# Optimization experiments

Hardware: AMD Instinct MI355X
Metric: run time of the kernel (lower is better)

The kernel has to match this reference:

```python
"""Hybrid autoregressive decoder layer with parallel head groups.

Each layer computes:
  xn = RMSNorm(h)
  z  = xn @ w_in, one combined projection whose columns are split into
       [pool channels | NSA queries | K/V for compressed, selected and window branches | NSA branch gates]
  mixer A (4 channel groups): causal multi-scale mean pooling (windows 2/4/8/16, cumulative-sum form) minus
       the token itself, then a per-group linear map and a per-channel scale
  mixer B (24 heads, 4 KV groups): native sparse attention with compressed-block, gathered top-k selected-block
       and banded sliding-window branches combined by sigmoid gates; QK-norm and partial rotary (first quarter of dims)
  h += concat(mixer A, mixer B) @ w_o
  h += W_down( silu(causal_dwconv3(W_gate xn2)) * (W_up xn2) ),  xn2 = RMSNorm(h)
  h += RMSNorm(p[i] @ w_ple_proj) * sigmoid(RMSNorm(h) @ w_ple_gate)

Inputs: x (BATCH, SEQ, D_MODEL) f32, p (DEPTH, BATCH, SEQ, 256) f32, positions (BATCH, SEQ) int32,
per-layer weights stacked on a leading DEPTH axis. Output: (BATCH, SEQ, D_MODEL).
"""
import jax, jax.numpy as jnp
from jax import lax

D_MODEL = 4096
BATCH = 1
SEQ = 16384
DEPTH = 1

MIX_WIDTH = D_MODEL
POOL_WIDTH = D_MODEL // 4
POOL_WINDOWS = (2, 4, 8, 16)
POOL_GROUPS = len(POOL_WINDOWS)
POOL_GROUP_DIM = POOL_WIDTH // POOL_GROUPS
HEAD_DIM = 128
N_HEADS = (MIX_WIDTH - POOL_WIDTH) // HEAD_DIM
N_KV = 4
HPG = N_HEADS // N_KV
KV_WIDTH = N_KV * HEAD_DIM
ROT_DIM = HEAD_DIM // 4
ROPE_THETA = 500000.0
CMP_LEN = 32
CMP_STRIDE = 16
CMP_HIDDEN = 256
SLC_LEN = 64
SLC_TOPK = 16
WIN = 512
Q_BLOCK = 128
D_FF = 11008
CONV_W = 3
PLE_DIM = 256
EPS = 1e-6
NEG = -1e30
BIG = 1e9
OFF_Q = POOL_WIDTH
OFF_KV = OFF_Q + N_HEADS * HEAD_DIM
OFF_G = OFF_KV + 6 * KV_WIDTH
IN_WIDTH = OFF_G + 3 * N_HEADS


def rms_norm(x, w):
    xf = x.astype(jnp.float32)
    y = xf * lax.rsqrt(jnp.mean(xf * xf, axis=-1, keepdims=True) + EPS)
    return (y * w.astype(jnp.float32)).astype(x.dtype)


def rope_partial(x, pos):
    half = ROT_DIM // 2
    inv = ROPE_THETA ** (-jnp.arange(0, ROT_DIM, 2, dtype=jnp.float32) / ROT_DIM)
    ang = pos.astype(jnp.float32)[..., None] * inv
    cos = jnp.cos(ang)[:, :, None, :].astype(x.dtype)
    sin = jnp.sin(ang)[:, :, None, :].astype(x.dtype)
    x1 = x[..., :half]
    x2 = x[..., half:ROT_DIM]
    return jnp.concatenate([x1 * cos - x2 * sin, x2 * cos + x1 * sin, x[..., ROT_DIM:]], axis=-1)


def masked_softmax(s, mask):
    s = jnp.where(mask, s.astype(jnp.float32), NEG)
    return jax.nn.softmax(s, axis=-1) * mask.astype(jnp.float32)


def pool_mixer(u, w_pool, scale):
    B, S, _ = u.shape
    ug = u.reshape(B, S, POOL_GROUPS, POOL_GROUP_DIM).astype(jnp.float32)
    t1 = jnp.arange(1, S + 1, dtype=jnp.float32)
    outs = []
    for gi, w in enumerate(POOL_WINDOWS):
        ch = ug[:, :, gi]
        c = jnp.cumsum(ch, axis=1)
        prev = jnp.pad(c, ((0, 0), (w, 0), (0, 0)))[:, :S]
        cnt = jnp.minimum(t1, float(w))[None, :, None]
        outs.append((c - prev) / cnt - ch)
    m = jnp.stack(outs, axis=2).astype(u.dtype)
    y = jnp.einsum("bsgc,gcd->bsgd", m, w_pool).reshape(B, S, POOL_WIDTH)
    return y * scale


def compress_blocks(kv, pos_emb, w1, w2):
    B, S = kv.shape[:2]
    n_cmp = (S - CMP_LEN) // CMP_STRIDE + 1
    idx = jnp.arange(n_cmp)[:, None] * CMP_STRIDE + jnp.arange(CMP_LEN)[None, :]
    blocks = kv[:, idx] + pos_emb[None, None, :, None, :]
    blocks = blocks.transpose(0, 1, 3, 2, 4).reshape(B, n_cmp, N_KV, CMP_LEN * HEAD_DIM)
    return jax.nn.gelu(blocks @ w1) @ w2


def nsa_attention(q, k_cmp, v_cmp, k_slc, v_slc, k_win, v_win, gates):
    B, S = q.shape[:2]
    n_cmp = k_cmp.shape[1]
    n_slc = S // SLC_LEN
    topk = min(SLC_TOPK, n_slc)
    r = SLC_LEN // CMP_STRIDE
    c = CMP_LEN // CMP_STRIDE
    scale = HEAD_DIM ** -0.5
    cmp_end = jnp.arange(n_cmp) * CMP_STRIDE + CMP_LEN - 1
    kb = k_slc.reshape(B, n_slc, SLC_LEN, N_KV, HEAD_DIM).transpose(0, 3, 1, 2, 4)
    vb = v_slc.reshape(B, n_slc, SLC_LEN, N_KV, HEAD_DIM).transpose(0, 3, 1, 2, 4)
    kw = jnp.pad(k_win, ((0, 0), (WIN, 0), (0, 0), (0, 0)))
    vw = jnp.pad(v_win, ((0, 0), (WIN, 0), (0, 0), (0, 0)))
    bi = jnp.arange(B)[:, None, None, None]
    gi = jnp.arange(N_KV)[None, :, None, None]
    blk_ids = jnp.arange(n_slc)
    pad_imp = r * n_slc + 4 - n_cmp

    def block(qb):
        s0 = qb * Q_BLOCK
        t = s0 + jnp.arange(Q_BLOCK)
        qx = lax.dynamic_slice_in_dim(q, s0, Q_BLOCK, axis=1).reshape(B, Q_BLOCK, N_KV, HPG, HEAD_DIM)
        s_c = jnp.einsum("bqghd,bngd->bghqn", qx, k_cmp) * scale
        p_c = masked_softmax(s_c, cmp_end[None, :] <= t[:, None])
        o_c = jnp.einsum("bghqn,bngd->bqghd", p_c.astype(v_cmp.dtype), v_cmp)
        imp = jnp.pad(p_c.sum(axis=2), ((0, 0), (0, 0), (0, 0), (0, pad_imp)))
        imp_slc = jnp.zeros(imp.shape[:3] + (n_slc,), jnp.float32)
        for m in range(r):
            for n in range(c):
                o = m + n
                imp_slc = imp_slc + imp[..., o:o + r * n_slc:r]
        cur = (t // SLC_LEN)[:, None]
        jj = blk_ids[None, :]
        forced = (jj == 0) | (jj == cur) | (jj == cur - 1)
        sel = jnp.where(jj > cur, NEG, jnp.where(forced, BIG, imp_slc))
        _, idx = lax.top_k(sel, topk)
        ks = kb[bi, gi, idx].reshape(B, N_KV, Q_BLOCK, topk * SLC_LEN, HEAD_DIM)
        vs = vb[bi, gi, idx].reshape(B, N_KV, Q_BLOCK, topk * SLC_LEN, HEAD_DIM)
        kpos = (idx[..., None] * SLC_LEN + jnp.arange(SLC_LEN)).reshape(B, N_KV, 1, Q_BLOCK, topk * SLC_LEN)
        s_s = jnp.einsum("bqghd,bgqkd->bghqk", qx, ks) * scale
        p_s = masked_softmax(s_s, kpos <= t[None, None, None, :, None])
        o_s = jnp.einsum("bghqk,bgqkd->bqghd", p_s.astype(vs.dtype), vs)
        kband = lax.dynamic_slice_in_dim(kw, s0, WIN + Q_BLOCK, axis=1)
        vband = lax.dynamic_slice_in_dim(vw, s0, WIN + Q_BLOCK, axis=1)
        kp = s0 - WIN + jnp.arange(WIN + Q_BLOCK)
        m_w = (kp[None, :] <= t[:, None]) & (kp[None, :] > t[:, None] - WIN) & (kp[None, :] >= 0)
        s_w = jnp.einsum("bqghd,bkgd->bghqk", qx, kband) * scale
        p_w = masked_softmax(s_w, m_w)
        o_w = jnp.einsum("bghqk,bkgd->bqghd", p_w.astype(vband.dtype), vband)
        g = lax.dynamic_slice_in_dim(gates, s0, Q_BLOCK, axis=1)
        shp = (B, Q_BLOCK, N_HEADS, HEAD_DIM)
        out = (g[..., 0:1] * o_c.reshape(shp) + g[..., 1:2] * o_s.reshape(shp)
               + g[..., 2:3] * o_w.reshape(shp))
        return out.reshape(B, Q_BLOCK, N_HEADS * HEAD_DIM)

    out = lax.map(block, jnp.arange(S // Q_BLOCK))
    return out.transpose(1, 0, 2, 3).reshape(B, S, N_HEADS * HEAD_DIM)


def causal_dwconv(a, w, b):
    S = a.shape[1]
    ap = jnp.pad(a, ((0, 0), (CONV_W - 1, 0), (0, 0)))
    y = b
    for k in range(CONV_W):
        y = y + ap[:, k:k + S] * w[k]
    return y


def setup_inputs(seed: int = 0) -> dict:
    key = jax.random.key(seed)
    ks = jax.random.split(key, 32)

    def nrm(k, shape, s):
        return jax.random.normal(k, shape, jnp.float32) * s

    def gain(k, shape):
        return 1.0 + 0.02 * jax.random.normal(k, shape, jnp.float32)

    L = DEPTH
    return {
        "x": nrm(ks[0], (BATCH, SEQ, D_MODEL), 1.0),
        "p": nrm(ks[1], (DEPTH, BATCH, SEQ, PLE_DIM), 1.0),
        "positions": jnp.broadcast_to(jnp.arange(SEQ, dtype=jnp.int32)[None, :], (BATCH, SEQ)),
        "norm1_w": gain(ks[2], (L, D_MODEL)),
        "w_in": nrm(ks[3], (L, D_MODEL, IN_WIDTH), D_MODEL ** -0.5),
        "w_pool": nrm(ks[4], (L, POOL_GROUPS, POOL_GROUP_DIM, POOL_GROUP_DIM), POOL_GROUP_DIM ** -0.5),
        "pool_scale": gain(ks[5], (L, POOL_WIDTH)),
        "q_norm_w": gain(ks[6], (L, HEAD_DIM)),
        "k_norm_cmp_w": gain(ks[7], (L, HEAD_DIM)),
        "k_norm_slc_w": gain(ks[8], (L, HEAD_DIM)),
        "k_norm_win_w": gain(ks[9], (L, HEAD_DIM)),
        "cmp_pos_k": nrm(ks[10], (L, CMP_LEN, HEAD_DIM), 0.02),
        "cmp_pos_v": nrm(ks[11], (L, CMP_LEN, HEAD_DIM), 0.02),
        "cmp_k_w1": nrm(ks[12], (L, CMP_LEN * HEAD_DIM, CMP_HIDDEN), (CMP_LEN * HEAD_DIM) ** -0.5),
        "cmp_k_w2": nrm(ks[13], (L, CMP_HIDDEN, HEAD_DIM), CMP_HIDDEN ** -0.5),
        "cmp_v_w1": nrm(ks[14], (L, CMP_LEN * HEAD_DIM, CMP_HIDDEN), (CMP_LEN * HEAD_DIM) ** -0.5),
        "cmp_v_w2": nrm(ks[15], (L, CMP_HIDDEN, HEAD_DIM), CMP_HIDDEN ** -0.5),
        "w_o": nrm(ks[16], (L, MIX_WIDTH, D_MODEL), MIX_WIDTH ** -0.5),
        "norm2_w": gain(ks[17], (L, D_MODEL)),
        "w_ffn_in": nrm(ks[18], (L, D_MODEL, 2 * D_FF), D_MODEL ** -0.5),
        "conv_w": nrm(ks[19], (L, CONV_W, D_FF), CONV_W ** -0.5),
        "conv_b": nrm(ks[20], (L, D_FF), 0.01),
        "w_ffn_out": nrm(ks[21], (L, D_FF, D_MODEL), D_FF ** -0.5),
        "w_ple_proj": nrm(ks[22], (L, PLE_DIM, D_MODEL), PLE_DIM ** -0.5),
        "ple_norm_w": gain(ks[23], (L, D_MODEL)),
        "ple_gate_norm_w": gain(ks[24], (L, D_MODEL)),
        "w_ple_gate": nrm(ks[25], (L, D_MODEL, D_MODEL), D_MODEL ** -0.5),
    }


def reference(x, p, positions, norm1_w, w_in, w_pool, pool_scale, q_norm_w, k_norm_cmp_w, k_norm_slc_w,
              k_norm_win_w, cmp_pos_k, cmp_pos_v, cmp_k_w1, cmp_k_w2, cmp_v_w1, cmp_v_w2, w_o, norm2_w,
              w_ffn_in, conv_w, conv_b, w_ffn_out, w_ple_proj, ple_norm_w, ple_gate_norm_w, w_ple_gate):
    B, S, _ = x.shape
    n_cmp = (S - CMP_LEN) // CMP_STRIDE + 1
    cmp_end = jnp.arange(n_cmp) * CMP_STRIDE + CMP_LEN - 1
    pos_cmp = positions[:, cmp_end]
    h = x
    for i in range(DEPTH):
        xn = rms_norm(h, norm1_w[i])
        z = xn @ w_in[i]

        def kv(j):
            return z[..., OFF_KV + j * KV_WIDTH:OFF_KV + (j + 1) * KV_WIDTH].reshape(B, S, N_KV, HEAD_DIM)

        u = z[..., :POOL_WIDTH]
        q = z[..., OFF_Q:OFF_KV].reshape(B, S, N_HEADS, HEAD_DIM)
        q = rope_partial(rms_norm(q, q_norm_w[i]), positions)
        kc = compress_blocks(kv(0), cmp_pos_k[i], cmp_k_w1[i], cmp_k_w2[i])
        kc = rope_partial(rms_norm(kc, k_norm_cmp_w[i]), pos_cmp)
        vc = compress_blocks(kv(1), cmp_pos_v[i], cmp_v_w1[i], cmp_v_w2[i])
        k_s = rope_partial(rms_norm(kv(2), k_norm_slc_w[i]), positions)
        v_s = kv(3)
        k_w = rope_partial(rms_norm(kv(4), k_norm_win_w[i]), positions)
        v_w = kv(5)
        gates = jax.nn.sigmoid(z[..., OFF_G:].astype(jnp.float32)).astype(x.dtype).reshape(B, S, N_HEADS, 3)
        o_attn = nsa_attention(q, kc, vc, k_s, v_s, k_w, v_w, gates)
        o_pool = pool_mixer(u, w_pool[i], pool_scale[i])
        h = h + jnp.concatenate([o_pool, o_attn], axis=-1) @ w_o[i]
        hn = rms_norm(h, norm2_w[i])
        ab = hn @ w_ffn_in[i]
        a = causal_dwconv(ab[..., :D_FF], conv_w[i], conv_b[i])
        h = h + (jax.nn.silu(a) * ab[..., D_FF:]) @ w_ffn_out[i]
        e = rms_norm(p[i] @ w_ple_proj[i], ple_norm_w[i])
        g = jax.nn.sigmoid(rms_norm(h, ple_gate_norm_w[i]) @ w_ple_gate[i])
        h = h + e * g
    return h
```

## Files before the change

kernel.hip:

```cpp
#include <hip/hip_runtime.h>
#include <cstdio>
#include <cstdint>

#ifndef PROBE_DBL
#define PROBE_DBL 0
#endif
#define REP(k) _Pragma("unroll") for (int rep_ = 0; rep_ < 1 + ((PROBE_DBL >> (k)) & 1); ++rep_)
#ifndef MK_ONE_LAUNCH
#define MK_ONE_LAUNCH 1
#endif

#define LAS __attribute__((address_space(3)))
typedef unsigned short bf16_t;
typedef short bf16x8 __attribute__((ext_vector_type(8)));
typedef short s16x4 __attribute__((ext_vector_type(4)));
typedef float f32x2 __attribute__((ext_vector_type(2)));
typedef float f32x4 __attribute__((ext_vector_type(4)));
typedef float f32x16 __attribute__((ext_vector_type(16)));
typedef unsigned u32x2 __attribute__((ext_vector_type(2)));
typedef unsigned u32x4 __attribute__((ext_vector_type(4)));

constexpr int S_ = 16384, DM = 4096, INW = 7240, LDZ = 7424, POOLW = 1024, NH = 24, NKV = 4, HPG = 6, HD = 128;
constexpr int OFF_Q = 1024, OFF_KV = 4096, OFF_G = 7168, DFF = 11008, NFI = 22016, PLE = 256, NGATE = 72;
constexpr int ZROWS = S_ + 64, XNROWS = S_ + 256, CHUNK = 8192;
constexpr float EPS = 1e-6f;
constexpr float SM_C = 0.08838834764831845f * 1.4426950408889634f;
constexpr int NWAVES = 8, NTHREADS = 512;

constexpr size_t al256(size_t x) { return (x + 255) / 256 * 256; }
constexpr size_t WS_CTL   = 0;
constexpr size_t CTL_BYTES = 262144;
constexpr size_t WS_SSQ1 = WS_CTL + 65536, WS_SSQ2 = WS_CTL + 131072;
constexpr size_t WS_WIN   = WS_CTL + CTL_BYTES;
constexpr size_t WS_WO    = WS_WIN + al256((size_t)LDZ * DM * 2);
constexpr size_t WS_WFI   = WS_WO + al256((size_t)DM * DM * 2);
constexpr size_t WS_WFO   = WS_WFI + al256((size_t)NFI * DM * 2);
constexpr size_t WS_WG    = WS_WFO + al256((size_t)DM * DFF * 2);
constexpr size_t WS_WPLE  = WS_WG + al256((size_t)DM * DM * 2);
constexpr size_t WS_WPOOL = WS_WPLE + al256((size_t)DM * PLE * 2);
constexpr size_t WS_WC1K  = WS_WPOOL + al256((size_t)1024 * 256 * 2);
constexpr size_t WS_WC1V  = WS_WC1K + al256((size_t)256 * 4096 * 2);
constexpr size_t WS_COS   = WS_WC1V + al256((size_t)256 * 4096 * 2);
constexpr size_t WS_SIN   = WS_COS + al256((size_t)S_ * 16 * 4);
constexpr size_t WS_TAB   = WS_SIN + al256((size_t)S_ * 16 * 4);
constexpr size_t WS_XNP   = WS_TAB + 4096;
constexpr size_t WS_XN    = WS_XNP + (size_t)2 * DM * 2;
constexpr size_t WS_PB    = WS_XN + al256((size_t)XNROWS * DM * 2);
constexpr size_t WS_R     = WS_PB + al256((size_t)S_ * PLE * 2);
constexpr size_t WS_Z     = WS_R;
constexpr size_t WS_M     = WS_Z + al256((size_t)ZROWS * LDZ * 2);
constexpr size_t WS_G     = WS_M + al256((size_t)S_ * POOLW * 2);
constexpr size_t WS_H1    = WS_G + al256((size_t)S_ * NGATE * 4);
constexpr size_t WS_KC    = WS_H1 + al256((size_t)8192 * 256 * 4);
constexpr size_t WS_VC    = WS_KC + al256((size_t)4 * 1024 * 128 * 2);
constexpr size_t WS_L     = WS_VC + al256((size_t)4 * 1024 * 128 * 2);
constexpr size_t WS_OACC  = WS_L + al256((size_t)S_ * NH * 4);
constexpr size_t WS_IMPP  = WS_OACC + al256((size_t)S_ * 3072 * 4);
constexpr size_t WS_IMPF  = WS_IMPP + al256((size_t)S_ * 4 * 256 * 4);
constexpr size_t WS_BM    = WS_IMPF + al256((size_t)S_ * 4 * 256 * 4);
constexpr size_t WS_MIX   = WS_BM + al256((size_t)S_ * 4 * 8 * 4);
constexpr size_t WS_END_A = WS_MIX + al256((size_t)S_ * DM * 2);
constexpr size_t WS_ERAW  = WS_R;
constexpr size_t WS_ACT   = WS_ERAW + al256((size_t)S_ * DM * 2);
constexpr size_t WS_ERSTD = WS_ACT + al256((size_t)S_ * DFF * 2);
constexpr size_t WS_END_B = WS_ERSTD + al256((size_t)S_ * 4);
static_assert(WS_ERAW + (size_t)S_ * DM * 2 <= WS_Z + (size_t)ZROWS * LDZ * 2, "eraw must fit inside the dead z region while mix is still being read");
constexpr size_t WS_NEED  = WS_END_A > WS_END_B ? WS_END_A : WS_END_B;
static_assert(WS_MIX >= WS_END_B || true, "");

constexpr int LDS_STAGE = 131072;
constexpr int LDS_MISC  = LDS_STAGE;
constexpr int LDS_XCH   = LDS_STAGE + 64;
constexpr int LDS_BYTES = LDS_XCH + 4096;

__device__ __forceinline__ unsigned cvt_pk_bf16(float lo, float hi) { unsigned r; asm volatile("v_cvt_pk_bf16_f32 %0, %1, %2" : "=v"(r) : "v"(lo), "v"(hi)); return r; }
__device__ __forceinline__ float bf_lo(unsigned u) { return __uint_as_float(u << 16); }
__device__ __forceinline__ float bf_hi(unsigned u) { return __uint_as_float(u & 0xffff0000u); }
__device__ __forceinline__ float bf2f(bf16_t b) { return __uint_as_float(((unsigned)b) << 16); }
__device__ __forceinline__ float wave_sum(float v) {
#pragma unroll
    for (int o = 32; o >= 1; o >>= 1) v += __shfl_xor(v, o);
    return v;
}
__device__ __forceinline__ float wave_max(float v) {
#pragma unroll
    for (int o = 32; o >= 1; o >>= 1) v = fmaxf(v, __shfl_xor(v, o));
    return v;
}
__device__ __forceinline__ float sigmoidf_(float x) { return 1.0f / (1.0f + __expf(-x)); }

#define XB_TMO      128
#define XB_XCNT(j)  (256  + 64 * (j))
#define XB_XSUB(j)  (1280 + 64 * (j))
#define XB_XGEN(j)  (2304 + 64 * (j))
#define XB_TOP      3328
#define XB_TOPGEN   3392
#define XCD_BAR_WORDS 3456
#define XB_SPIN_CAP (1u << 18)
__device__ __forceinline__ unsigned xb_ld(unsigned* p)              { return __hip_atomic_load(p, __ATOMIC_RELAXED, __HIP_MEMORY_SCOPE_AGENT); }
__device__ __forceinline__ unsigned xb_add(unsigned* p, unsigned v) { return __hip_atomic_fetch_add(p, v, __ATOMIC_RELAXED, __HIP_MEMORY_SCOPE_AGENT); }
__device__ __forceinline__ unsigned xb_xcc_id() { return (unsigned)__builtin_amdgcn_s_getreg((3 << 11) | 20) & 0xFu; }
#define XB_SPIN(cond, bar) do { unsigned _sp = 0; while (cond) { __builtin_amdgcn_s_sleep(1); \
    if ((++_sp & 255u) == 0u) { if (xb_ld(&(bar)[XB_TMO])) break; if (_sp > XB_SPIN_CAP) { atomicAdd(&(bar)[XB_TMO], 1u); break; } } } } while (0)
struct XcdBarrier { unsigned* bar; unsigned x; volatile LAS unsigned* st; };
__device__ __forceinline__ XcdBarrier xcd_barrier_post(unsigned* bar, volatile LAS unsigned* st) {
    XcdBarrier b; b.bar = bar; b.x = xb_xcc_id(); b.st = st;
    if (threadIdx.x == 0) (void)xb_add(&bar[XB_XCNT(b.x)], 1u);
    return b;
}
__device__ __forceinline__ void xcd_barrier_complete(unsigned* bar, unsigned x, unsigned& nloc, unsigned& nx) {
    const unsigned G = gridDim.x * gridDim.y * gridDim.z;
    unsigned sum, cnt, mine, sp = 0u;
    for (;;) {
        sum = 0u; cnt = 0u; mine = 0u;
#pragma unroll
        for (unsigned j = 0; j < 16; ++j) { const unsigned c = xb_ld(&bar[XB_XCNT(j)]); sum += c; cnt += (c > 0u) ? 1u : 0u; mine = (j == x) ? c : mine; }
        if (sum == G) break;
        __builtin_amdgcn_s_sleep(1);
        if ((++sp & 255u) == 0u) { if (xb_ld(&bar[XB_TMO])) break; if (sp > XB_SPIN_CAP) { atomicAdd(&bar[XB_TMO], 1u); break; } }
    }
    nloc = mine > 0u ? mine : 1u; nx = cnt > 0u ? cnt : 1u;
}
__device__ __forceinline__ void xcd_barrier(const XcdBarrier& b) {
    asm volatile("s_waitcnt vmcnt(0)" ::: "memory");
    __syncthreads();
    if (threadIdx.x == 0) {
        unsigned* bar = b.bar;
        __builtin_amdgcn_s_waitcnt(0);
        unsigned nloc = b.st[0], nx = b.st[1];
        if (nloc == 0u) { xcd_barrier_complete(bar, b.x, nloc, nx); b.st[0] = nloc; b.st[1] = nx; }
        const unsigned old = xb_add(&bar[XB_XSUB(b.x)], 1u);
        const unsigned gen = old / nloc;
        if (old + 1u == (gen + 1u) * nloc) {
            __builtin_amdgcn_fence(__ATOMIC_RELEASE, "agent");
            asm volatile("s_waitcnt vmcnt(0)" ::: "memory");
            const unsigned og = xb_add(&bar[XB_TOP], 1u);
            const unsigned tg = og / nx;
            if (og + 1u == (tg + 1u) * nx) xb_add(&bar[XB_TOPGEN], 1u);
            else XB_SPIN(xb_ld(&bar[XB_TOPGEN]) == tg, bar);
            __builtin_amdgcn_fence(__ATOMIC_ACQUIRE, "agent");
            xb_add(&bar[XB_XGEN(b.x)], 1u);
            asm volatile("s_waitcnt vmcnt(0)" ::: "memory");
        } else {
            XB_SPIN(xb_ld(&bar[XB_XGEN(b.x)]) == gen, bar);
            __builtin_amdgcn_fence(__ATOMIC_ACQUIRE, "agent");
            asm volatile("s_waitcnt vmcnt(0)" ::: "memory");
        }
    }
    __syncthreads();
}

struct Params {
    const float* x; const float* p; const int* positions; const float* norm1_w; const float* w_in; const float* w_pool; const float* pool_scale;
    const float* q_norm_w; const float* k_norm_cmp_w; const float* k_norm_slc_w; const float* k_norm_win_w; const float* cmp_pos_k; const float* cmp_pos_v;
    const float* cmp_k_w1; const float* cmp_k_w2; const float* cmp_v_w1; const float* cmp_v_w2; const float* w_o; const float* norm2_w; const float* w_ffn_in;
    const float* conv_w; const float* conv_b; const float* w_ffn_out; const float* w_ple_proj; const float* ple_norm_w; const float* ple_gate_norm_w; const float* w_ple_gate;
    float* out; unsigned char* ws; int ph_lo, ph_hi;
};

namespace pg8 {
constexpr int BM = 256, BK = 64, HALF = 128, HTB = HALF * BK * 2, STAGE_BYTES = 8 * HTB, NXCD = 8, WGM = 8;
__host__ __device__ __forceinline__ int lds_byte(int r, int c) { const int st = (r >> 4) * 2 + (c >> 5), rr = r & 15, cc = c & 31, ob = rr * 64 + cc * 2; return st * 1024 + (ob ^ (((ob >> 9) & 1) << 5)); }
__host__ __device__ __forceinline__ void stage_rc(int b, int& R, int& C) { const int st = b / 1024, sb = b % 1024, swz = sb ^ (((sb >> 9) & 1) << 5); R = (st >> 1) * 16 + swz / 64; C = (st & 1) * 32 + (swz % 64) / 2; }
__host__ __device__ __forceinline__ int perm32(int rho) { const int n = rho >> 4, i = rho & 15; return 8 * (i >> 2) + 4 * n + (i & 3); }
struct Unit { int pm, pn; };

struct StaticOrder {
    int nM, nN, nwg, G, c;
    __device__ void init(int nM_, int nN_, int G_, int c_) { nM = nM_; nN = nN_; nwg = nM * nN; G = G_; c = c_; }
    __device__ bool next(int i, Unit& u) const {
        const long L = (long)i * G + c; if (L >= nwg) return false;
        int wgid = (int)L; { const int q = nwg / NXCD, r = nwg % NXCD, xcd = wgid % NXCD, off = wgid / NXCD; wgid = (xcd < r ? xcd * (q + 1) : r * (q + 1) + (xcd - r) * q) + off; }
        const int nig = WGM * nN, gid = wgid / nig, fm = gid * WGM, gsz = (nM - fm) < WGM ? (nM - fm) : WGM;
        u.pm = fm + ((wgid % nig) % gsz); u.pn = (wgid % nig) / gsz; return true;
    }
};

struct GStd {
    const char* A; const char* B; unsigned lda, ldb; int nt;
    __device__ __forceinline__ const char* a_base(const Unit& u) const { return A + (size_t)u.pm * 256 * lda * 2; }
    __device__ __forceinline__ const char* b_base(const Unit& u) const { return B + (size_t)u.pn * 256 * ldb * 2; }
    __device__ __forceinline__ size_t kpairA() const { return 256; }
};
struct GPool {
    const char* A; const char* B; unsigned lda, ldb; int nt;
    __device__ __forceinline__ const char* a_base(const Unit& u) const { return A + (size_t)u.pm * 256 * lda * 2 + (size_t)u.pn * 512; }
    __device__ __forceinline__ const char* b_base(const Unit& u) const { return B + (size_t)u.pn * 256 * ldb * 2; }
    __device__ __forceinline__ size_t kpairA() const { return 256; }
};
struct GCmp {
    const char* Z; const char* Bk; const char* Bv; unsigned lda, ldb; int nt;
    __device__ __forceinline__ const char* a_base(const Unit& u) const { const int which = u.pm >> 4, g = (u.pm >> 2) & 3, rt = u.pm & 3;
        return Z + (size_t)(OFF_KV + which * 512 + g * 128) * 2 + (size_t)rt * 256 * lda * 2; }
    __device__ __forceinline__ const char* b_base(const Unit& u) const { return (u.pm >> 4) ? Bv : Bk; }
    __device__ __forceinline__ size_t kpairA() const { return (size_t)LDZ * 2; }
};

struct EpiBf16 {
    static constexpr bool PERM = true;
    bf16_t* O; int ldc;
    __device__ __forceinline__ void operator()(const f32x4 (&acc)[2][2][4][2], const Unit& u, int wr, int wc, int fr, int fq) const {
        const int row0 = u.pm * BM + wr * 64 + fr, col0 = u.pn * BM + wc * 32 + 8 * fq;
#pragma unroll
        for (int ai = 0; ai < 2; ++ai)
#pragma unroll
            for (int m = 0; m < 4; ++m) { bf16_t* rowp = O + (size_t)(row0 + ai * HALF + m * 16) * ldc + col0;
#pragma unroll
                for (int bj = 0; bj < 2; ++bj) { const f32x4 v0 = acc[ai][bj][m][0], v1 = acc[ai][bj][m][1];
                    u32x4 w; w.x = cvt_pk_bf16(v0[0], v0[1]); w.y = cvt_pk_bf16(v0[2], v0[3]); w.z = cvt_pk_bf16(v1[0], v1[1]); w.w = cvt_pk_bf16(v1[2], v1[3]);
                    *(u32x4*)(rowp + bj * HALF) = w; } }
    }
};
struct EpiBf16Scale {
    static constexpr bool PERM = true;
    bf16_t* O; int ldc; const float* colscale;
    __device__ __forceinline__ void operator()(const f32x4 (&acc)[2][2][4][2], const Unit& u, int wr, int wc, int fr, int fq) const {
        const int row0 = u.pm * BM + wr * 64 + fr, col0 = u.pn * BM + wc * 32 + 8 * fq;
#pragma unroll
        for (int bj = 0; bj < 2; ++bj) { const f32x4 s0 = *(const f32x4*)(colscale + col0 + bj * HALF), s1 = *(const f32x4*)(colscale + col0 + bj * HALF + 4);
#pragma unroll
            for (int ai = 0; ai < 2; ++ai)
#pragma unroll
                for (int m = 0; m < 4; ++m) { bf16_t* rowp = O + (size_t)(row0 + ai * HALF + m * 16) * ldc + col0;
                    const f32x4 v0 = acc[ai][bj][m][0] * s0, v1 = acc[ai][bj][m][1] * s1;
                    u32x4 w; w.x = cvt_pk_bf16(v0[0], v0[1]); w.y = cvt_pk_bf16(v0[2], v0[3]); w.z = cvt_pk_bf16(v1[0], v1[1]); w.w = cvt_pk_bf16(v1[2], v1[3]);
                    *(u32x4*)(rowp + bj * HALF) = w; } }
    }
};
struct EpiResF32 {
    static constexpr bool PERM = false;
    const float* base; float* C; int ldc; int row_off;
    __device__ __forceinline__ void operator()(const f32x4 (&acc)[2][2][4][2], const Unit& u, int wr, int wc, int fr, int fq) const {
        const int row0 = u.pm * BM + wr * 64 + fr + row_off, col0 = u.pn * BM + wc * 32 + 4 * fq;
#pragma unroll
        for (int ai = 0; ai < 2; ++ai)
#pragma unroll
            for (int m = 0; m < 4; ++m) { const size_t off = (size_t)(row0 + ai * HALF + m * 16) * ldc + col0;
#pragma unroll
                for (int bj = 0; bj < 2; ++bj)
#pragma unroll
                    for (int n = 0; n < 2; ++n) { const f32x4 b = *(const f32x4*)(base + off + bj * HALF + n * 16); *(f32x4*)(C + off + bj * HALF + n * 16) = b + acc[ai][bj][m][n]; }
                asm volatile("" ::: "memory"); }
    }
};
struct EpiResNorm {
    static constexpr bool PERM = false;
    const float* base; float* C; bf16_t* XN; const float* nw; float* ssq; int ldc;
    __device__ __forceinline__ void operator()(const f32x4 (&acc)[2][2][4][2], const Unit& u, int wr, int wc, int fr, int fq) const {
        const int row0 = u.pm * BM + wr * 64 + fr, col0 = u.pn * BM + wc * 32 + 4 * fq;
        f32x4 wv[2][2];
#pragma unroll
        for (int bj = 0; bj < 2; ++bj)
#pragma unroll
            for (int n = 0; n < 2; ++n) wv[bj][n] = *(const f32x4*)(nw + col0 + bj * HALF + n * 16);
        f32x4 bv[2][2][2];
#pragma unroll
        for (int bj = 0; bj < 2; ++bj)
#pragma unroll
            for (int n = 0; n < 2; ++n) bv[0][bj][n] = *(const f32x4*)(base + (size_t)row0 * ldc + col0 + bj * HALF + n * 16);
#pragma unroll
        for (int rg = 0; rg < 8; ++rg) { const int ai = rg >> 2, m = rg & 3; const int row = row0 + ai * HALF + m * 16; const size_t off = (size_t)row * ldc + col0;
            if (rg < 7) { const int ai2 = (rg + 1) >> 2, m2 = (rg + 1) & 3; const size_t off2 = (size_t)(row0 + ai2 * HALF + m2 * 16) * ldc + col0;
#pragma unroll
                for (int bj = 0; bj < 2; ++bj)
#pragma unroll
                    for (int n = 0; n < 2; ++n) bv[(rg + 1) & 1][bj][n] = *(const f32x4*)(base + off2 + bj * HALF + n * 16); }
            float s = 0.f;
#pragma unroll
            for (int bj = 0; bj < 2; ++bj)
#pragma unroll
                for (int n = 0; n < 2; ++n) { const f32x4 v = bv[rg & 1][bj][n] + acc[ai][bj][m][n];
                    *(f32x4*)(C + off + bj * HALF + n * 16) = v; s += v[0] * v[0] + v[1] * v[1] + v[2] * v[2] + v[3] * v[3];
                    u32x2 o; o.x = cvt_pk_bf16(v[0] * wv[bj][n][0], v[1] * wv[bj][n][1]); o.y = cvt_pk_bf16(v[2] * wv[bj][n][2], v[3] * wv[bj][n][3]);
                    *(u32x2*)(XN + off + bj * HALF + n * 16) = o; }
            s += __shfl_xor(s, 16); s += __shfl_xor(s, 32);
            if (fq == 0) unsafeAtomicAdd(ssq + row, s);
        }
    }
};
struct EpiCmpGelu {
    static constexpr bool PERM = false;
    float* H; const float* bias;
    __device__ __forceinline__ void operator()(const f32x4 (&acc)[2][2][4][2], const Unit& u, int wr, int wc, int fr, int fq) const {
        const int row0 = u.pm * BM + wr * 64 + fr, col0 = wc * 32 + 4 * fq; const float* bs = bias + (u.pm >> 4) * 256;
#pragma unroll
        for (int ai = 0; ai < 2; ++ai)
#pragma unroll
            for (int m = 0; m < 4; ++m) { float* rowp = H + (size_t)(row0 + ai * HALF + m * 16) * 256 + col0;
#pragma unroll
                for (int bj = 0; bj < 2; ++bj)
#pragma unroll
                    for (int n = 0; n < 2; ++n) { const f32x4 b = *(const f32x4*)(bs + col0 + bj * HALF + n * 16); f32x4 v = acc[ai][bj][m][n] + b;
#pragma unroll
                        for (int j = 0; j < 4; ++j) { const float xx = v[j], uu = 0.7978845608028654f * (xx + 0.044715f * xx * xx * xx); const float th = 1.0f - 2.0f / (1.0f + __expf(2.0f * uu)); v[j] = 0.5f * xx * (1.0f + th); }
                        *(f32x4*)(rowp + bj * HALF + n * 16) = v; } }
    }
};
struct EpiGate {
    static constexpr bool PERM = false;
    float* C; const bf16_t* eraw; const float* erstd; const float* pw; const float* ssq; int ldc;
    __device__ __forceinline__ void operator()(const f32x4 (&acc)[2][2][4][2], const Unit& u, int wr, int wc, int fr, int fq) const {
        const int row0 = u.pm * BM + wr * 64 + fr, col0 = u.pn * BM + wc * 32 + 4 * fq;
        f32x4 wv[2][2];
#pragma unroll
        for (int bj = 0; bj < 2; ++bj)
#pragma unroll
            for (int n = 0; n < 2; ++n) wv[bj][n] = *(const f32x4*)(pw + col0 + bj * HALF + n * 16);
        f32x4 bv[2][2][2]; u32x2 ev[2][2][2]; float rsv[2], rgv[2];
#pragma unroll
        for (int bj = 0; bj < 2; ++bj)
#pragma unroll
            for (int n = 0; n < 2; ++n) { bv[0][bj][n] = *(const f32x4*)(C + (size_t)row0 * ldc + col0 + bj * HALF + n * 16); ev[0][bj][n] = *(const u32x2*)(eraw + (size_t)row0 * ldc + col0 + bj * HALF + n * 16); }
        rsv[0] = erstd[row0]; rgv[0] = ssq[row0];
#pragma unroll
        for (int rg = 0; rg < 8; ++rg) { const int ai = rg >> 2, m = rg & 3; const int row = row0 + ai * HALF + m * 16; const size_t off = (size_t)row * ldc + col0;
            if (rg < 7) { const int ai2 = (rg + 1) >> 2, m2 = (rg + 1) & 3; const int row2 = row0 + ai2 * HALF + m2 * 16; const size_t off2 = (size_t)row2 * ldc + col0;
#pragma unroll
                for (int bj = 0; bj < 2; ++bj)
#pragma unroll
                    for (int n = 0; n < 2; ++n) { bv[(rg + 1) & 1][bj][n] = *(const f32x4*)(C + off2 + bj * HALF + n * 16); ev[(rg + 1) & 1][bj][n] = *(const u32x2*)(eraw + off2 + bj * HALF + n * 16); }
                rsv[(rg + 1) & 1] = erstd[row2]; rgv[(rg + 1) & 1] = ssq[row2]; }
            const float rs = rsv[rg & 1], rg_ = rsqrtf(rgv[rg & 1] * (1.0f / DM) + EPS);
#pragma unroll
            for (int bj = 0; bj < 2; ++bj)
#pragma unroll
                for (int n = 0; n < 2; ++n) { const f32x4 b = bv[rg & 1][bj][n]; const u32x2 e = ev[rg & 1][bj][n]; const f32x4 a = acc[ai][bj][m][n]; f32x4 o;
                    o[0] = b[0] + bf_lo(e.x) * rs * wv[bj][n][0] * sigmoidf_(a[0] * rg_); o[1] = b[1] + bf_hi(e.x) * rs * wv[bj][n][1] * sigmoidf_(a[1] * rg_);
                    o[2] = b[2] + bf_lo(e.y) * rs * wv[bj][n][2] * sigmoidf_(a[2] * rg_); o[3] = b[3] + bf_hi(e.y) * rs * wv[bj][n][3] * sigmoidf_(a[3] * rg_);
                    *(f32x4*)(C + off + bj * HALF + n * 16) = o; }
        }
    }
};
struct GFfn {
    const char* A; const char* B; unsigned lda, ldb; int nt;
    __device__ __forceinline__ const char* a_base(const Unit& u) const { return A + ((long)u.pm * 254 - 2) * (long)lda * 2; }
    __device__ __forceinline__ const char* b_base(const Unit& u) const { return B + (size_t)u.pn * 256 * ldb * 2; }
    __device__ __forceinline__ size_t kpairA() const { return 256; }
};
template <int CTRL> __device__ __forceinline__ float dpp_f(float v) { return __int_as_float(__builtin_amdgcn_update_dpp(0, __float_as_int(v), CTRL, 0xf, 0xf, false)); }
struct EpiFfn {
    static constexpr bool PERM = true;
    bf16_t* ACT; const float* cw; const float* cb; LAS float* X; const float* ssq;
    __device__ __forceinline__ void operator()(const f32x4 (&acc)[2][2][4][2], const Unit& u, int wr, int wc, int fr, int fq) const {
        const int colw = wc * 32 + 8 * fq;
        float rsv[2][4];
#pragma unroll
        for (int ai = 0; ai < 2; ++ai)
#pragma unroll
            for (int m = 0; m < 4; ++m) { const long t = (long)u.pm * 254 - 2 + ai * HALF + wr * 64 + m * 16 + fr; rsv[ai][m] = (t >= 0 && t < S_) ? rsqrtf(ssq[t] * (1.0f / DM) + EPS) : 0.f; }
        if (fr >= 14) {
#pragma unroll
            for (int ai = 0; ai < 2; ++ai)
#pragma unroll
                for (int n = 0; n < 2; ++n) *(LAS f32x4*)(X + ((2 * ai + wr) * 2 + (fr - 14)) * 128 + colw + 4 * n) = acc[ai][0][3][n] * rsv[ai][3];
        }
        asm volatile("s_waitcnt lgkmcnt(0)" ::: "memory");
        __builtin_amdgcn_s_barrier(); asm volatile("" ::: "memory");
        __builtin_amdgcn_s_barrier(); asm volatile("" ::: "memory");
        const int f0 = u.pn * 128 + colw;
        f32x4 w0[2], w1[2], w2[2], cbv[2];
#pragma unroll
        for (int n = 0; n < 2; ++n) { w0[n] = *(const f32x4*)(cw + f0 + 4 * n); w1[n] = *(const f32x4*)(cw + DFF + f0 + 4 * n); w2[n] = *(const f32x4*)(cw + 2 * DFF + f0 + 4 * n); cbv[n] = *(const f32x4*)(cb + f0 + 4 * n); }
#pragma unroll
        for (int ai = 0; ai < 2; ++ai) {
            f32x4 pv[2];
            const int pseg = 2 * ai + wr - 1;
#pragma unroll
            for (int n = 0; n < 2; ++n) { pv[n] = (f32x4){0.f, 0.f, 0.f, 0.f}; if (pseg >= 0 && fr >= 14) pv[n] = *(const LAS f32x4*)(X + (pseg * 2 + (fr - 14)) * 128 + colw + 4 * n); }
#pragma unroll
            for (int m = 0; m < 4; ++m) {
                const int r = ai * HALF + wr * 64 + m * 16 + fr; const long t = (long)u.pm * 254 - 2 + r;
                unsigned ow[4];
#pragma unroll
                for (int n = 0; n < 2; ++n) {
                    const f32x4 cur = acc[ai][0][m][n] * rsv[ai][m], up = acc[ai][1][m][n] * rsv[ai][m]; f32x4 o;
#pragma unroll
                    for (int i = 0; i < 4; ++i) {
                        const float c1 = dpp_f<0x121>(cur[i]), p1 = dpp_f<0x121>(pv[n][i]), c2 = dpp_f<0x122>(cur[i]), p2 = dpp_f<0x122>(pv[n][i]);
                        const float x1 = fr >= 1 ? c1 : p1, x2 = fr >= 2 ? c2 : p2;
                        const float y = cbv[n][i] + w0[n][i] * x2 + w1[n][i] * x1 + w2[n][i] * cur[i];
                        o[i] = y * sigmoidf_(y) * up[i];
                    }
                    ow[2 * n] = cvt_pk_bf16(o[0], o[1]); ow[2 * n + 1] = cvt_pk_bf16(o[2], o[3]);
                    pv[n] = cur;
                }
                if (r >= 2 && t < S_) *(u32x4*)(ACT + (size_t)t * DFF + f0) = (u32x4){ow[0], ow[1], ow[2], ow[3]};
            }
        }
    }
};

template <class GD, class Epi>
__device__ __forceinline__ void gemm_phase(LAS unsigned char* lds, const GD g, const StaticOrder& S, const Epi& E) {
    const int tid = threadIdx.x, wid = __builtin_amdgcn_readfirstlane(tid >> 6), lane = tid & 63, wr = wid >> 2, wc = wid & 3, fr = lane & 15, fq = lane >> 4;
    const int nt = g.nt;
    unsigned voffA[2], voffB[2];
#pragma unroll
    for (int i = 0; i < 2; ++i) { int R, C; stage_rc(tid * 16 + i * 8192, R, C); const int Rb = Epi::PERM ? ((R & ~31) + perm32(R & 31)) : R;
        voffA[i] = (unsigned)(R * g.lda + C) * 2u; voffB[i] = (unsigned)(Rb * g.ldb + C) * 2u; }
    const size_t kpA = g.kpairA();
    const size_t hstepA = (size_t)HALF * g.lda * 2, hstepB = (size_t)HALF * g.ldb * 2;
    const unsigned ldsw = (unsigned)wid * 1024u;
    const int aoff = lds_byte(wr * 64 + fr, fq * 8), boff = lds_byte(wc * 32 + fr, fq * 8);
#define PG8_SA(b, h) (((b) * 2 + (h)) * HTB)
#define PG8_SB(b, h) ((4 + (b) * 2 + (h)) * HTB)
#define PG8_STAGE(bufoff, gbase, voff) do { _Pragma("unroll") for (int _i = 0; _i < 2; ++_i) \
        __builtin_amdgcn_global_load_lds((const unsigned*)((const char*)(gbase) + (voff)[_i]), (LAS unsigned*)(lds + (bufoff) + ldsw + _i * 8192), 16, 0, 0); } while (0)
#define PG8_LDA(dst, b, h) do { _Pragma("unroll") for (int m = 0; m < 4; ++m) _Pragma("unroll") for (int k = 0; k < 2; ++k) dst[m][k] = *(const LAS bf16x8*)(lds + PG8_SA(b, h) + aoff + m * 2048 + k * 1024); } while (0)
#define PG8_LDB(dst, b, h) do { _Pragma("unroll") for (int n = 0; n < 2; ++n) _Pragma("unroll") for (int k = 0; k < 2; ++k) dst[n][k] = *(const LAS bf16x8*)(lds + PG8_SB(b, h) + boff + n * 2048 + k * 1024); } while (0)
#define PG8_MMA(ai, bj, At, Bt) do { __builtin_amdgcn_s_setprio(1); _Pragma("unroll") for (int m = 0; m < 4; ++m) _Pragma("unroll") for (int n = 0; n < 2; ++n) _Pragma("unroll") for (int k = 0; k < 2; ++k) \
        acc[ai][bj][m][n] = __builtin_amdgcn_mfma_f32_16x16x32_bf16(Bt[n][k], At[m][k], acc[ai][bj][m][n], 0, 0, 0); __builtin_amdgcn_s_setprio(0); } while (0)
#define PG8_WAIT_V(n) asm volatile("s_waitcnt vmcnt(" #n ")" ::: "memory")
#define PG8_WAIT_L(n) asm volatile("s_waitcnt lgkmcnt(" #n ")" ::: "memory")
#define PG8_BAR __builtin_amdgcn_s_barrier()
#define PG8_SCHED __builtin_amdgcn_sched_barrier(0)
    Unit cur, nxt; int ui = 0;
    if (!S.next(0, cur)) return;
    f32x4 acc[2][2][4][2];
#pragma unroll
    for (int a = 0; a < 2; ++a)
#pragma unroll
        for (int b = 0; b < 2; ++b)
#pragma unroll
            for (int m = 0; m < 4; ++m)
#pragma unroll
                for (int n = 0; n < 2; ++n) acc[a][b][m][n] = (f32x4){0.f, 0.f, 0.f, 0.f};
    bf16x8 At[4][2], B0[2][2], B1[2][2];
    const char* cA = g.a_base(cur); const char* cB = g.b_base(cur);
    PG8_STAGE(PG8_SB(0, 0), cB, voffB); PG8_STAGE(PG8_SA(0, 0), cA, voffA); PG8_STAGE(PG8_SB(0, 1), cB + hstepB, voffB); PG8_STAGE(PG8_SA(0, 1), cA + hstepA, voffA);
    if (wr == 1) PG8_BAR;
    PG8_WAIT_V(4); PG8_BAR;
    PG8_STAGE(PG8_SB(1, 0), cB + 128, voffB); PG8_STAGE(PG8_SA(1, 0), cA + 128, voffA); PG8_STAGE(PG8_SB(1, 1), cB + hstepB + 128, voffB);
    PG8_WAIT_V(6); PG8_BAR;
    for (;;) {
        const bool has_next = S.next(ui + 1, nxt);
        const char* nA = has_next ? g.a_base(nxt) : cA; const char* nB = has_next ? g.b_base(nxt) : cB;
        for (int t = 0; t < nt; t += 2) {
            const bool last = (t == nt - 2);
            const char* a0 = cA + (size_t)(t >> 1) * kpA;
            const char* a1 = a0 + 128;
            const char* a2 = last ? nA : a0 + kpA; const char* b2 = last ? nB : cB + (size_t)(t + 2) * 128;
            const char* a3 = a2 + 128; const char* b3 = b2 + 128;
            PG8_LDB(B0, 0, 0); PG8_SCHED; PG8_LDA(At, 0, 0); PG8_STAGE(PG8_SA(1, 1), a1 + hstepA, voffA);
            PG8_WAIT_L(8); PG8_BAR; PG8_WAIT_L(0); PG8_MMA(0, 0, At, B0); PG8_BAR; PG8_SCHED;
            PG8_LDB(B1, 0, 1); PG8_STAGE(PG8_SB(0, 0), b2, voffB);
            PG8_BAR; PG8_WAIT_L(0); PG8_MMA(0, 1, At, B1); PG8_BAR;
            PG8_LDA(At, 0, 1); PG8_STAGE(PG8_SA(0, 0), a2, voffA);
            PG8_BAR; PG8_WAIT_L(0); PG8_MMA(1, 0, At, B0); PG8_BAR; PG8_SCHED;
            PG8_STAGE(PG8_SB(0, 1), b2 + hstepB, voffB);
            PG8_WAIT_V(6); PG8_BAR; PG8_MMA(1, 1, At, B1); PG8_BAR;
            PG8_LDB(B0, 1, 0); PG8_SCHED; PG8_LDA(At, 1, 0); PG8_STAGE(PG8_SA(0, 1), a2 + hstepA, voffA);
            PG8_WAIT_L(8); PG8_BAR; PG8_WAIT_L(0); PG8_MMA(0, 0, At, B0); PG8_BAR; PG8_SCHED;
            PG8_LDB(B1, 1, 1); PG8_STAGE(PG8_SB(1, 0), b3, voffB);
            PG8_BAR; PG8_WAIT_L(0); PG8_MMA(0, 1, At, B1); PG8_BAR;
            PG8_LDA(At, 1, 1); PG8_STAGE(PG8_SA(1, 0), a3, voffA);
            PG8_BAR; PG8_WAIT_L(0); PG8_MMA(1, 0, At, B0); PG8_BAR; PG8_SCHED;
            PG8_STAGE(PG8_SB(1, 1), b3 + hstepB, voffB);
            PG8_WAIT_V(6); PG8_BAR; PG8_MMA(1, 1, At, B1); PG8_BAR;
        }
        E(acc, cur, wr, wc, fr, fq);
        if (!has_next) break;
#pragma unroll
        for (int a = 0; a < 2; ++a)
#pragma unroll
            for (int b = 0; b < 2; ++b)
#pragma unroll
                for (int m = 0; m < 4; ++m)
#pragma unroll
                    for (int n = 0; n < 2; ++n) acc[a][b][m][n] = (f32x4){0.f, 0.f, 0.f, 0.f};
        cur = nxt; cA = nA; cB = nB; ++ui;
    }
    PG8_WAIT_V(0);
    if (wr == 0) PG8_BAR;
    PG8_BAR;
#undef PG8_SA
#undef PG8_SB
#undef PG8_STAGE
#undef PG8_LDA
#undef PG8_LDB
#undef PG8_MMA
#undef PG8_WAIT_V
#undef PG8_WAIT_L
#undef PG8_BAR
#undef PG8_SCHED
}
}

namespace att {
constexpr int KVBLK = 64;
constexpr int SHM_V = KVBLK * HD * 2, SHM_K = KVBLK * HD * 2, SHM_ATTN = 2 * SHM_V + 2 * SHM_K + NWAVES * 64 * 4;
#define KSWZ(row, colB) ((row) * 256 + ((colB) ^ (((row) & 7) << 4)))
#define SBAR() __builtin_amdgcn_sched_barrier(0)
__device__ __forceinline__ int crow(int r, int hi) { return (r & 3) + 8 * (r >> 2) + 4 * hi; }
__device__ __forceinline__ void qkt(f32x16& p0, f32x16& p1, const char* Ks, const bf16x8* qr, int r32, int hi) {
    p0 = f32x16{}; p1 = f32x16{};
    bf16x8 ka[2], kb[2];
    { const int cb = (hi * 8) * 2; ka[0] = *reinterpret_cast<const bf16x8*>(Ks + KSWZ(r32, cb)); kb[0] = *reinterpret_cast<const bf16x8*>(Ks + KSWZ(32 + r32, cb)); }
#pragma unroll
    for (int d0 = 0; d0 < 8; ++d0) {
        if (d0 < 7) { const int cb = ((d0 + 1) * 16 + hi * 8) * 2;
            ka[(d0 + 1) & 1] = *reinterpret_cast<const bf16x8*>(Ks + KSWZ(r32, cb)); kb[(d0 + 1) & 1] = *reinterpret_cast<const bf16x8*>(Ks + KSWZ(32 + r32, cb)); }
        SBAR();
        p0 = __builtin_amdgcn_mfma_f32_32x32x16_bf16(ka[d0 & 1], qr[d0], p0, 0, 0, 0);
        p1 = __builtin_amdgcn_mfma_f32_32x32x16_bf16(kb[d0 & 1], qr[d0], p1, 0, 0, 0);
        SBAR();
    }
}
__device__ __forceinline__ int v_st(int k, int c) { const int kk = (k & ~0xC) | ((k & 4) << 1) | ((k & 8) >> 1); return ((kk >> 3) * 4 + (c >> 5)) * 512 + ((kk & 7) * 32 + (c & 31)) * 2; }
__device__ __forceinline__ int v_rd_base(int lane) { return ((lane & 3) << 3) | (((lane >> 2) & 3) << 6) | (((lane >> 4) & 1) << 5) | (((lane >> 5) & 1) << 8); }
constexpr int v_rd_off(int d0, int ks, int half) { return d0 * 512 + ks * 4096 + half * 2048; }
__device__ __forceinline__ s16x4 tr_read(int vb, int off) { return __builtin_amdgcn_ds_read_tr16_b64_v4i16((LAS s16x4*)(unsigned long)(unsigned)(vb + off)); }
__device__ __forceinline__ void pv_d0(f32x16* o, int vb, bf16x8 pa0, bf16x8 pa1, bf16x8 pa2, bf16x8 pa3) {
    s16x4 L[2][4], H[2][4];
#pragma unroll
    for (int d0 = 0; d0 < 4; ++d0) { L[0][d0] = tr_read(vb, v_rd_off(d0, 0, 0)); H[0][d0] = tr_read(vb, v_rd_off(d0, 0, 1)); }
#pragma unroll
    for (int ks = 0; ks < 4; ++ks) {
        if (ks < 3) {
#pragma unroll
            for (int d0 = 0; d0 < 4; ++d0) { L[(ks + 1) & 1][d0] = tr_read(vb, v_rd_off(d0, ks + 1, 0)); H[(ks + 1) & 1][d0] = tr_read(vb, v_rd_off(d0, ks + 1, 1)); }
        }
        const bf16x8 pa = ks == 0 ? pa0 : (ks == 1 ? pa1 : (ks == 2 ? pa2 : pa3));
#pragma unroll
        for (int d0 = 0; d0 < 4; ++d0) { const s16x4 l = L[ks & 1][d0], h = H[ks & 1][d0];
            o[d0] = __builtin_amdgcn_mfma_f32_32x32x16_bf16(pa, (bf16x8){l[0], l[1], l[2], l[3], h[0], h[1], h[2], h[3]}, o[d0], 0, 0, 0); }
    }
}
__device__ __forceinline__ void pack_p(const f32x16& p0, const f32x16& p1, bf16x8& pa0, bf16x8& pa1, bf16x8& pa2, bf16x8& pa3) {
#define PK4(P, BASE, OUT) do { unsigned a0 = cvt_pk_bf16(P[BASE + 0], P[BASE + 1]), a1 = cvt_pk_bf16(P[BASE + 2], P[BASE + 3]);   \
    unsigned b0 = cvt_pk_bf16(P[BASE + 4], P[BASE + 5]), b1 = cvt_pk_bf16(P[BASE + 6], P[BASE + 7]);                              \
    auto r0 = __builtin_amdgcn_permlane32_swap(a0, b0, false, false); auto r1 = __builtin_amdgcn_permlane32_swap(a1, b1, false, false); \
    u32x4 w = {r0[0], r1[0], r0[1], r1[1]}; OUT = *reinterpret_cast<bf16x8*>(&w); } while (0)
    PK4(p0, 0, pa0); PK4(p0, 8, pa1); PK4(p1, 0, pa2); PK4(p1, 8, pa3);
#undef PK4
}

enum { MODE_CMP = 0, MODE_WIN = 1, MODE_SLC = 2 };
struct AttnArgs {
    const bf16_t* Z; const bf16_t* KC; const bf16_t* VC; const float* G; float* L; float* OACC; bf16_t* MIX; const unsigned* BM; const float* TAB;
};
template <int MODE>
__device__ __forceinline__ void attn_unit(const AttnArgs& a, LAS char* ldsL, int qt, int g, int hp) {
    char* lds = (char*)ldsL;
    const int tid = threadIdx.x, wid = __builtin_amdgcn_readfirstlane(tid >> 6), lane = tid & 63, r32 = lane & 31, hi = lane >> 5;
    float* li_l = (float*)(lds + LDS_XCH) + wid * 64;
    const int t0 = MODE == MODE_SLC ? qt * 40 : qt * 128;
    const int tq_raw = MODE == MODE_SLC ? t0 + wid * 5 + r32 / 6 : t0 + wid * 16 + (r32 & 15);
    const bool rvalid = MODE == MODE_SLC ? (r32 < 30 && tq_raw < S_) : true;
    const int tq = tq_raw < S_ ? tq_raw : S_ - 1;
    const int hq = MODE == MODE_SLC ? g * HPG + r32 % 6 : g * HPG + hp * 2 + (r32 >> 4);
    const int tlast = MODE == MODE_SLC ? ((t0 + 39) < S_ ? (t0 + 39) : S_ - 1) : t0 + 127;
    const bf16_t* Kb; const bf16_t* Vb; long ldk;
    if (MODE == MODE_CMP) { Kb = a.KC + (size_t)g * 1024 * HD; Vb = a.VC + (size_t)g * 1024 * HD; ldk = HD; }
    else if (MODE == MODE_WIN) { Kb = a.Z + OFF_KV + 4 * 512 + g * HD; Vb = a.Z + OFF_KV + 5 * 512 + g * HD; ldk = LDZ; }
    else { Kb = a.Z + OFF_KV + 2 * 512 + g * HD; Vb = a.Z + OFF_KV + 3 * 512 + g * HD; ldk = LDZ; }
    int j0, j1;
    if (MODE == MODE_CMP) { j0 = 0; j1 = (((t0 + 127 - 31) >> 4) >> 6) + 1; }
    else if (MODE == MODE_WIN) { j0 = (t0 - 511) > 0 ? ((t0 - 511) >> 6) : 0; j1 = ((t0 + 127) >> 6) + 1; }
    else { j0 = 0; j1 = (tlast >> 6) + 1; }
    int klo, khi;
    if (MODE == MODE_CMP) { klo = 0; khi = tq >= 31 ? ((tq - 31) >> 4) : -1; }
    else if (MODE == MODE_WIN) { klo = tq - 511; khi = tq; }
    else { klo = 0; khi = rvalid ? tq : -1; }
    float negBC = -a.TAB[512 + (MODE == MODE_CMP ? 0 : (MODE == MODE_SLC ? 1 : 2))];
    bf16x8 qr[8];
    { const bf16_t* Qw = a.Z + (size_t)tq * LDZ + OFF_Q + hq * HD + hi * 8;
#pragma unroll
      for (int d0 = 0; d0 < 8; ++d0) qr[d0] = *reinterpret_cast<const bf16x8*>(Qw + d0 * 16); }
    f32x16 o[4] = {}; float lsum = 0.f;
    unsigned soK[2], soV[2];
#pragma unroll
    for (int i = 0; i < 2; ++i) { const int p = (wid + 8 * i) * 64 + lane;
        { const int row = p >> 4, c = (p & 15) ^ (row & 7); soK[i] = (unsigned)(row * ldk + c * 8) * 2u; }
        { const int sub = p >> 5, within = p & 31, kk = (sub >> 2) * 8 + (within >> 2), c = (sub & 3) * 32 + (within & 3) * 8, k = (kk & ~0xC) | ((kk & 4) << 1) | ((kk & 8) >> 1);
          soV[i] = (unsigned)(k * ldk + c) * 2u; } }
    const int vb0 = (int)(uintptr_t)(LAS char*)ldsL + 16384 + v_rd_base(lane);
#define ISSUE(jt) do { const int _b = ((jt) - j0) & 3; const char* _kp = (const char*)Kb + (size_t)(jt) * KVBLK * ldk * 2; const char* _vp = (const char*)Vb + (size_t)(jt) * KVBLK * ldk * 2; \
    _Pragma("unroll") for (int _i = 0; _i < 2; ++_i) { \
        __builtin_amdgcn_global_load_lds((const unsigned*)(_kp + soK[_i]), (LAS unsigned*)(ldsL + _b * 32768 + (wid + 8 * _i) * 1024), 16, 0, 0); \
        __builtin_amdgcn_global_load_lds((const unsigned*)(_vp + soV[_i]), (LAS unsigned*)(ldsL + _b * 32768 + 16384 + (wid + 8 * _i) * 1024), 16, 0, 0); } } while (0)
    unsigned bmw = 0u;
    if (MODE == MODE_SLC) bmw = a.BM[((size_t)tq * 4 + g) * 8];
    asm volatile("s_waitcnt vmcnt(0) lgkmcnt(0)" : "+v"(bmw), "+v"(negBC), "+v"(qr[0]), "+v"(qr[1]), "+v"(qr[2]), "+v"(qr[3]), "+v"(qr[4]), "+v"(qr[5]), "+v"(qr[6]), "+v"(qr[7]) :: "memory");
    __builtin_amdgcn_s_barrier();
    asm volatile("" ::: "memory");
    ISSUE(j0); if (j0 + 1 < j1) ISSUE(j0 + 1); if (j0 + 2 < j1) ISSUE(j0 + 2);
    for (int j = j0; j < j1; ++j) {
        const int buf = (j - j0) & 3;
        if (j + 2 < j1) asm volatile("s_waitcnt vmcnt(8)" ::: "memory"); else if (j + 1 < j1) asm volatile("s_waitcnt vmcnt(4)" ::: "memory"); else asm volatile("s_waitcnt vmcnt(0)" ::: "memory");
        __builtin_amdgcn_s_barrier();
        asm volatile("" ::: "memory");
        if (j + 3 < j1) ISSUE(j + 3);
        int lhi = khi;
        if (MODE == MODE_SLC) { if (!((bmw >> (j & 31)) & 1u)) lhi = -1; }
        const int kb = j * KVBLK;
        const bool l_any = (kb + 63 >= klo) && (kb <= lhi);
        const bool l_full = (kb >= klo) && (kb + 63 <= lhi);
        if (__any(l_any)) {
            f32x16 p0, p1;
            qkt(p0, p1, lds + buf * 32768, qr, r32, hi);
            if (__all(l_full || !l_any)) {
                const float off = l_any ? negBC : -1.0e30f;
#pragma unroll
                for (int r = 0; r < 16; ++r) { p0[r] = __builtin_amdgcn_exp2f(fmaf(p0[r], SM_C, off)); p1[r] = __builtin_amdgcn_exp2f(fmaf(p1[r], SM_C, off)); }
            } else {
#pragma unroll
                for (int r = 0; r < 16; ++r) { const int k0i = kb + crow(r, hi), k1i = k0i + 32;
                    const float e0 = __builtin_amdgcn_exp2f(fmaf(p0[r], SM_C, negBC)), e1 = __builtin_amdgcn_exp2f(fmaf(p1[r], SM_C, negBC));
                    p0[r] = (k0i >= klo && k0i <= lhi) ? e0 : 0.f; p1[r] = (k1i >= klo && k1i <= lhi) ? e1 : 0.f; }
            }
            float ps = 0.f;
#pragma unroll
            for (int r = 0; r < 16; ++r) ps += p0[r] + p1[r];
            lsum += ps;
            bf16x8 pa0, pa1, pa2, pa3; pack_p(p0, p1, pa0, pa1, pa2, pa3);
            pv_d0(o, vb0 + buf * 32768, pa0, pa1, pa2, pa3);
        }
        if (MODE == MODE_SLC) { if (((j + 1) & 31) == 0 && j + 1 < j1) { bmw = a.BM[((size_t)tq * 4 + g) * 8 + ((j + 1) >> 5)]; asm volatile("s_waitcnt vmcnt(0)" : "+v"(bmw) :: "memory"); } }
    }
#undef ISSUE
    lsum += __shfl_xor(lsum, 32);
    if (hi == 0) li_l[r32] = lsum;
    if (MODE == MODE_CMP) { if (hi == 0) a.L[(size_t)tq * NH + hq] = lsum; }
    asm volatile("s_waitcnt lgkmcnt(0)" ::: "memory");
#pragma unroll
    for (int r = 0; r < 16; ++r) {
        const int orow = crow(r, hi); const float lv = li_l[orow]; const float rl = lv > 0.f ? 1.0f / lv : 0.f;
        const int t = MODE == MODE_SLC ? t0 + wid * 5 + orow / 6 : t0 + wid * 16 + (orow & 15);
        const int h = MODE == MODE_SLC ? g * HPG + orow % 6 : g * HPG + hp * 2 + (orow >> 4);
        if (MODE == MODE_SLC && (orow >= 30 || t >= S_)) continue;
        const float gt = a.G[(size_t)t * NGATE + h * 3 + (MODE == MODE_CMP ? 0 : (MODE == MODE_SLC ? 1 : 2))] * rl;
        float* oa = a.OACC + (size_t)t * 3072 + h * HD + r32;
#pragma unroll
        for (int d0 = 0; d0 < 4; ++d0) {
            const float v = o[d0][r] * gt;
            if (MODE == MODE_CMP) oa[d0 * 32] = v;
            else if (MODE == MODE_WIN) oa[d0 * 32] += v;
            else a.MIX[(size_t)t * DM + POOLW + h * HD + d0 * 32 + r32] = (bf16_t)(cvt_pk_bf16(oa[d0 * 32] + v, 0.f) & 0xffffu);
        }
    }
}

__device__ __forceinline__ void imp_task(const AttnArgs& a, float* IMPP, float* IMPF, int tqi, int g) {
    const int lane = threadIdx.x & 63, fr = lane & 15, fq = lane >> 4;
    const int t = tqi * 16 + fr;
    const int tmax = tqi * 16 + 15;
    if (tmax < 31) return;
    const int lim = t >= 31 ? ((t - 31) >> 4) : -1;
    const int nstep = ((((tmax - 31) >> 4) >> 6) + 1) * 4;
    const float negBC = -a.TAB[512];
    bf16x8 qf[HPG][4]; float rl[HPG];
#pragma unroll
    for (int h = 0; h < HPG; ++h) {
        const bf16_t* qp = a.Z + (size_t)t * LDZ + OFF_Q + (g * HPG + h) * HD + fq * 8;
#pragma unroll
        for (int ks = 0; ks < 4; ++ks) qf[h][ks] = *reinterpret_cast<const bf16x8*>(qp + ks * 32);
        const float lv = a.L[(size_t)t * NH + g * HPG + h]; rl[h] = lv > 0.f ? 1.0f / lv : 0.f;
    }
    const bf16_t* kbase = a.KC + (size_t)g * 1024 * HD + (size_t)fr * HD + fq * 8;
    bf16x8 kf[4], kn[4];
#pragma unroll
    for (int ks = 0; ks < 4; ++ks) kf[ks] = *reinterpret_cast<const bf16x8*>(kbase + ks * 32);
    float* op = IMPP + ((size_t)t * 4 + g) * 256 + fq; float* of = IMPF + ((size_t)t * 4 + g) * 256 + fq;
    for (int st = 0; st < nstep; ++st) {
        const int sn = (st + 1 < nstep) ? st + 1 : st;
#pragma unroll
        for (int ks = 0; ks < 4; ++ks) kn[ks] = *reinterpret_cast<const bf16x8*>(kbase + (size_t)sn * 16 * HD + ks * 32);
        f32x4 imp4 = {0.f, 0.f, 0.f, 0.f};
        const int n0 = st * 16 + fq * 4;
#pragma unroll
        for (int h = 0; h < HPG; ++h) {
            f32x4 acc = {0.f, 0.f, 0.f, 0.f};
#pragma unroll
            for (int ks = 0; ks < 4; ++ks) acc = __builtin_amdgcn_mfma_f32_16x16x32_bf16(kf[ks], qf[h][ks], acc, 0, 0, 0);
#pragma unroll
            for (int i = 0; i < 4; ++i) { const float e = __builtin_amdgcn_exp2f(fmaf(acc[i], SM_C, negBC)) * rl[h]; imp4[i] += (n0 + i <= lim) ? e : 0.f; }
        }
        op[st * 4] = imp4[0] + 2.0f * (imp4[1] + imp4[2] + imp4[3]);
        of[st * 4] = imp4[0];
#pragma unroll
        for (int ks = 0; ks < 4; ++ks) kf[ks] = kn[ks];
    }
}

__device__ __forceinline__ void topk_task(const float* IMPP, const float* IMPF, unsigned* BM, int t, int g) {
    const int lane = threadIdx.x & 63;
    const int cur = t >> 6;
    unsigned nib = 0u;
    if (cur <= 15) { const int jb = lane * 4;
#pragma unroll
        for (int c = 0; c < 4; ++c) if (jb + c <= cur) nib |= 1u << c; }
    else {
        const size_t base = ((size_t)t * 4 + g) * 256;
        const int jb = lane * 4;
        unsigned key[4];
        {
            f32x4 pp = {0.f, 0.f, 0.f, 0.f}, ff = {0.f, 0.f, 0.f, 0.f};
            if (jb <= cur) { pp = *(const f32x4*)(IMPP + base + jb); ff = *(const f32x4*)(IMPF + base + jb); }
            float fnext = __shfl_down(ff[0], 1);
            if (lane == 63) fnext = 0.f;
            const float v0 = pp[0] + ff[1], v1 = pp[1] + ff[2], v2 = pp[2] + ff[3], v3 = pp[3] + fnext;
            key[0] = (jb + 0 >= 1 && jb + 0 <= cur - 2) ? __float_as_uint(fmaxf(v0, 0.f)) + 1u : 0u;
            key[1] = (jb + 1 >= 1 && jb + 1 <= cur - 2) ? __float_as_uint(fmaxf(v1, 0.f)) + 1u : 0u;
            key[2] = (jb + 2 >= 1 && jb + 2 <= cur - 2) ? __float_as_uint(fmaxf(v2, 0.f)) + 1u : 0u;
            key[3] = (jb + 3 >= 1 && jb + 3 <= cur - 2) ? __float_as_uint(fmaxf(v3, 0.f)) + 1u : 0u;
        }
        unsigned prefix = 0u; bool exact = false;
        for (int b = 30; b >= 0; --b) {
            const unsigned trial = prefix | (1u << b);
            const int cnt = __popcll(__ballot(key[0] >= trial)) + __popcll(__ballot(key[1] >= trial)) + __popcll(__ballot(key[2] >= trial)) + __popcll(__ballot(key[3] >= trial));
            if (cnt >= 13) { prefix = trial; if (cnt == 13) { exact = true; break; } }
        }
#pragma unroll
        for (int c = 0; c < 4; ++c) if (exact ? (key[c] >= prefix) : (key[c] > prefix)) nib |= 1u << c;
        if (!exact) {
            int need = 13 - (__popcll(__ballot(key[0] > prefix)) + __popcll(__ballot(key[1] > prefix)) + __popcll(__ballot(key[2] > prefix)) + __popcll(__ballot(key[3] > prefix)));
            unsigned tie = 0u;
#pragma unroll
            for (int c = 0; c < 4; ++c) if (key[c] == prefix) tie |= 1u << c;
            for (int guard = 0; need > 0 && guard < 16; ++guard) {
                const unsigned long long any = __ballot(tie != 0u);
                if (any == 0ull) break;
                const int L = __builtin_ctzll(any);
                if (lane == L) { const unsigned low = tie & (0u - tie); nib |= low; tie ^= low; }
                --need;
            }
        }
        if (lane == 0) nib |= 1u;
        if (lane == (cur >> 2)) nib |= 1u << (cur & 3);
        if (lane == ((cur - 1) >> 2)) nib |= 1u << ((cur - 1) & 3);
    }
    unsigned x = nib << (4 * (lane & 7));
    x |= __shfl_xor(x, 1); x |= __shfl_xor(x, 2); x |= __shfl_xor(x, 4);
    if ((lane & 7) == 0) BM[((size_t)t * 4 + g) * 8 + (lane >> 3)] = x;
}
#undef KSWZ
}

template <bool FFN_REMAP = false>
__device__ __forceinline__ void convT(const float* __restrict__ src, int K, int N, bf16_t* __restrict__ dst, int ldd, LAS float* tile, int bid, int nb) {
    const int tid = threadIdx.x, tk = K >> 6, tn = (N + 63) >> 6, total = tk * tn;
    for (int idx = bid; idx < total; idx += nb) {
        const int nti = idx % tn, kti = idx / tn;
        const int r = tid >> 4, c4 = (tid & 15) * 4, ng = nti * 64 + c4;
#pragma unroll
        for (int h = 0; h < 2; ++h) {
            f32x4 v = {0.f, 0.f, 0.f, 0.f};
            if (ng < N) v = *(const f32x4*)(src + (size_t)(kti * 64 + r + h * 32) * N + ng);
            LAS float* tp = tile + (r + h * 32) * 65 + c4;
            tp[0] = v[0]; tp[1] = v[1]; tp[2] = v[2]; tp[3] = v[3];
        }
        __syncthreads();
        const int n = tid >> 3, k8 = (tid & 7) * 8, ngl = nti * 64 + n;
        float e[8];
#pragma unroll
        for (int i = 0; i < 8; ++i) e[i] = tile[(k8 + i) * 65 + n];
        if (ngl < N) { u32x4 w; w.x = cvt_pk_bf16(e[0], e[1]); w.y = cvt_pk_bf16(e[2], e[3]); w.z = cvt_pk_bf16(e[4], e[5]); w.w = cvt_pk_bf16(e[6], e[7]);
            int drow = ngl; if (FFN_REMAP) { const int up = ngl >= DFF ? 1 : 0, f = ngl - up * DFF; drow = (f >> 7) * 256 + up * 128 + (f & 127); }
            *(u32x4*)(dst + (size_t)drow * ldd + kti * 64 + k8) = w; }
        __syncthreads();
    }
}
__device__ __forceinline__ void rmsnorm_rows(const float* __restrict__ src, const float* __restrict__ w, bf16_t* __restrict__ dst, int rows, int gw, int nw) {
    const int lane = threadIdx.x & 63;
    for (int row = gw; row < rows; row += nw) {
        const f32x4* sp = (const f32x4*)(src + (size_t)row * DM);
        f32x4 v[16]; float ss = 0.f;
#pragma unroll
        for (int i = 0; i < 16; ++i) { v[i] = sp[lane + 64 * i]; ss += v[i][0] * v[i][0] + v[i][1] * v[i][1] + v[i][2] * v[i][2] + v[i][3] * v[i][3]; }
        ss = wave_sum(ss);
        const float rstd = rsqrtf(ss * (1.0f / DM) + EPS);
#pragma unroll
        for (int i = 0; i < 16; ++i) { const f32x4 ww = ((const f32x4*)w)[lane + 64 * i];
            u32x2 o; o.x = cvt_pk_bf16(v[i][0] * rstd * ww[0], v[i][1] * rstd * ww[1]); o.y = cvt_pk_bf16(v[i][2] * rstd * ww[2], v[i][3] * rstd * ww[3]);
            *(u32x2*)(dst + (size_t)row * DM + (lane + 64 * i) * 4) = o; }
    }
}

struct Ptrs {
    bf16_t *Win, *Wo, *Wfi, *Wfo, *Wg, *Wple, *Wpool, *Wc1k, *Wc1v, *XN, *PB, *Z, *M, *KC, *VC, *MIX, *ACT, *ERAW;
    float *COS, *SIN, *TAB, *G, *H1, *L, *OACC, *IMPP, *IMPF, *ERSTD; unsigned* BM;
};

__device__ __forceinline__ void phase_prologue(const Params& P, const Ptrs& W, LAS unsigned char* lds) {
    const int bid = blockIdx.x, nb = gridDim.x, tid = threadIdx.x, lane = tid & 63, wv = tid >> 6;
    const int gw = bid * NWAVES + wv, nw = nb * NWAVES; const size_t gt = (size_t)bid * NTHREADS + tid, ntot = (size_t)nb * NTHREADS;
    LAS float* tile = (LAS float*)lds;
    rmsnorm_rows(P.x, P.norm1_w, W.XN, S_, gw, nw);
    convT(P.w_in, DM, INW, W.Win, DM, tile, bid, nb);
    for (size_t i = gt; i < (size_t)(LDZ - INW) * DM / 8; i += ntot) *(u32x4*)(W.Win + (size_t)INW * DM + i * 8) = (u32x4){0u, 0u, 0u, 0u};
    convT(P.w_o, DM, DM, W.Wo, DM, tile, bid, nb);
    convT<true>(P.w_ffn_in, DM, NFI, W.Wfi, DM, tile, bid, nb);
    for (size_t i = gt; i < (size_t)2 * DM / 8; i += ntot) *(u32x4*)(W.XN - 2 * DM + i * 8) = (u32x4){0u, 0u, 0u, 0u};
    convT(P.w_ffn_out, DFF, DM, W.Wfo, DFF, tile, bid, nb);
    convT(P.w_ple_gate, DM, DM, W.Wg, DM, tile, bid, nb);
    convT(P.w_ple_proj, PLE, DM, W.Wple, PLE, tile, bid, nb);
    for (int g = 0; g < 4; ++g) convT(P.w_pool + (size_t)g * 65536, 256, 256, W.Wpool + (size_t)g * 65536, 256, tile, bid, nb);
    convT(P.cmp_k_w1, 4096, 256, W.Wc1k, 4096, tile, bid, nb);
    convT(P.cmp_v_w1, 4096, 256, W.Wc1v, 4096, tile, bid, nb);
    for (size_t i = gt; i < (size_t)S_ * PLE / 8; i += ntot) { const f32x4 a = *(const f32x4*)(P.p + i * 8), b = *(const f32x4*)(P.p + i * 8 + 4);
        u32x4 w; w.x = cvt_pk_bf16(a[0], a[1]); w.y = cvt_pk_bf16(a[2], a[3]); w.z = cvt_pk_bf16(b[0], b[1]); w.w = cvt_pk_bf16(b[2], b[3]); *(u32x4*)(W.PB + i * 8) = w; }
    for (size_t i = gt; i < (size_t)S_ * 16; i += ntot) { const int t = (int)(i >> 4), fi = (int)(i & 15);
        const float inv = exp2f(-(float)fi * (18.931568569324174f / 16.0f)); const float ang = (float)P.positions[t] * inv;
        const double ad = (double)ang; const double kk = rint(ad * 0.15915494309189535); const float rf = (float)(ad - kk * 6.283185307179586);
        W.COS[i] = __cosf(rf); W.SIN[i] = __sinf(rf); }
    for (int o = gw; o < 512; o += nw) { const int which = o >> 8, j = o & 255; const float* pe = which ? P.cmp_pos_v : P.cmp_pos_k; const float* w1 = which ? P.cmp_v_w1 : P.cmp_k_w1;
        float s = 0.f; for (int r = lane; r < 4096; r += 64) s += pe[r] * w1[(size_t)r * 256 + j];
        s = wave_sum(s); if (lane == 0) W.TAB[o] = s; }
    if (gw == 0) { float mq = fmaxf(fabsf(P.q_norm_w[lane]), fabsf(P.q_norm_w[lane + 64])); mq = wave_max(mq);
        float mc = wave_max(fmaxf(fabsf(P.k_norm_cmp_w[lane]), fabsf(P.k_norm_cmp_w[lane + 64])));
        float ms = wave_max(fmaxf(fabsf(P.k_norm_slc_w[lane]), fabsf(P.k_norm_slc_w[lane + 64])));
        float mw = wave_max(fmaxf(fabsf(P.k_norm_win_w[lane]), fabsf(P.k_norm_win_w[lane + 64])));
        const float c = 11.313708498984761f * 1.4426950408889634f * mq * 1.01f;
        if (lane == 0) { W.TAB[512] = c * mc; W.TAB[513] = c * ms; W.TAB[514] = c * mw; } }
}

__device__ __forceinline__ void phase_postz(const Params& P, const Ptrs& W, int gw, int nw) {
    const int tid = threadIdx.x, lane = tid & 63;
    const f32x2 wq = *(const f32x2*)(P.q_norm_w + 2 * lane), wks = *(const f32x2*)(P.k_norm_slc_w + 2 * lane), wkw = *(const f32x2*)(P.k_norm_win_w + 2 * lane);
    for (int t = gw; t < S_; t += nw) {
        bf16_t* zr = W.Z + (size_t)t * LDZ;
        float cs0 = 0.f, cs1 = 0.f, sn0 = 0.f, sn1 = 0.f;
        if (lane < 16) { const int i0 = (2 * lane) & 15; cs0 = W.COS[t * 16 + i0]; cs1 = W.COS[t * 16 + i0 + 1]; sn0 = W.SIN[t * 16 + i0]; sn1 = W.SIN[t * 16 + i0 + 1]; }
        for (int v = 0; v < 32; ++v) {
            const int col = v < 24 ? OFF_Q + v * HD : (v < 28 ? OFF_KV + 2 * 512 + (v - 24) * HD : OFF_KV + 4 * 512 + (v - 28) * HD);
            const f32x2 ww = v < 24 ? wq : (v < 28 ? wks : wkw);
            unsigned* ptr = (unsigned*)(zr + col) + lane;
            const unsigned u = *ptr; const float x0 = bf_lo(u), x1 = bf_hi(u);
            const float ss = wave_sum(x0 * x0 + x1 * x1);
            const float rstd = rsqrtf(ss * (1.0f / HD) + EPS);
            float y0 = x0 * rstd * ww[0], y1 = x1 * rstd * ww[1];
            const float p0 = __shfl_xor(y0, 8), p1 = __shfl_xor(y1, 8);
            if (lane < 8) { y0 = y0 * cs0 - p0 * sn0; y1 = y1 * cs1 - p1 * sn1; }
            else if (lane < 16) { y0 = y0 * cs0 + p0 * sn0; y1 = y1 * cs1 + p1 * sn1; }
            *ptr = cvt_pk_bf16(y0, y1);
        }
        for (int c = lane; c < NGATE; c += 64) W.G[(size_t)t * NGATE + c] = sigmoidf_(bf2f(zr[OFF_G + c]));
        {
            const int gi = lane >> 4, wlen = 2 << gi, c0 = lane * 16; const int cnt = (t + 1) < wlen ? (t + 1) : wlen;
            float s[16];
#pragma unroll
            for (int i = 0; i < 16; ++i) s[i] = 0.f;
            float cur[16];
            for (int i = 0; i < cnt; ++i) { const u32x4 a = *(const u32x4*)(W.Z + (size_t)(t - i) * LDZ + c0), b = *(const u32x4*)(W.Z + (size_t)(t - i) * LDZ + c0 + 8);
                const float e[16] = {bf_lo(a.x), bf_hi(a.x), bf_lo(a.y), bf_hi(a.y), bf_lo(a.z), bf_hi(a.z), bf_lo(a.w), bf_hi(a.w), bf_lo(b.x), bf_hi(b.x), bf_lo(b.y), bf_hi(b.y), bf_lo(b.z), bf_hi(b.z), bf_lo(b.w), bf_hi(b.w)};
#pragma unroll
                for (int q = 0; q < 16; ++q) { s[q] += e[q]; if (i == 0) cur[q] = e[q]; } }
            const float rc = 1.0f / (float)cnt;
            u32x4 o0, o1;
            o0.x = cvt_pk_bf16(s[0] * rc - cur[0], s[1] * rc - cur[1]); o0.y = cvt_pk_bf16(s[2] * rc - cur[2], s[3] * rc - cur[3]);
            o0.z = cvt_pk_bf16(s[4] * rc - cur[4], s[5] * rc - cur[5]); o0.w = cvt_pk_bf16(s[6] * rc - cur[6], s[7] * rc - cur[7]);
            o1.x = cvt_pk_bf16(s[8] * rc - cur[8], s[9] * rc - cur[9]); o1.y = cvt_pk_bf16(s[10] * rc - cur[10], s[11] * rc - cur[11]);
            o1.z = cvt_pk_bf16(s[12] * rc - cur[12], s[13] * rc - cur[13]); o1.w = cvt_pk_bf16(s[14] * rc - cur[14], s[15] * rc - cur[15]);
            *(u32x4*)(W.M + (size_t)t * POOLW + c0) = o0; *(u32x4*)(W.M + (size_t)t * POOLW + c0 + 8) = o1;
        }
    }
}

__device__ __forceinline__ void phase_cmpfin(const Params& P, const Ptrs& W) {
    const int tid = threadIdx.x, lane = tid & 63, gw = blockIdx.x * NWAVES + (tid >> 6), nw = gridDim.x * NWAVES;
    const f32x2 wk = *(const f32x2*)(P.k_norm_cmp_w + 2 * lane);
    for (int task = gw; task < 8192; task += nw) {
        const int tk = __builtin_amdgcn_readfirstlane(task);
        const int which = tk >> 12, g = (tk >> 10) & 3, n = tk & 1023;
        bf16_t* dst = (which ? W.VC : W.KC) + ((size_t)g * 1024 + n) * HD;
        if (n == 1023) { ((unsigned*)dst)[lane] = 0u; continue; }
        const float* h = W.H1 + (size_t)tk * 256; const float* w2 = which ? P.cmp_v_w2 : P.cmp_k_w2;
        float a0 = 0.f, a1 = 0.f;
        for (int j = 0; j < 256; ++j) { const float hj = h[j]; const f32x2 wv = *(const f32x2*)(w2 + j * HD + 2 * lane); a0 += hj * wv[0]; a1 += hj * wv[1]; }
        if (which == 0) {
            const float ss = wave_sum(a0 * a0 + a1 * a1); const float rstd = rsqrtf(ss * (1.0f / HD) + EPS);
            a0 = a0 * rstd * wk[0]; a1 = a1 * rstd * wk[1];
            const int tp = 16 * n + 31; const float p0 = __shfl_xor(a0, 8), p1 = __shfl_xor(a1, 8);
            if (lane < 16) { const int i0 = (2 * lane) & 15; const float cs0 = W.COS[tp * 16 + i0], cs1 = W.COS[tp * 16 + i0 + 1], sn0 = W.SIN[tp * 16 + i0], sn1 = W.SIN[tp * 16 + i0 + 1];
                if (lane < 8) { a0 = a0 * cs0 - p0 * sn0; a1 = a1 * cs1 - p1 * sn1; } else { a0 = a0 * cs0 + p0 * sn0; a1 = a1 * cs1 + p1 * sn1; } }
        }
        ((unsigned*)dst)[lane] = cvt_pk_bf16(a0, a1);
    }
}

__device__ __forceinline__ void phase_erstd(const Ptrs& W) {
    const int tid = threadIdx.x, lane = tid & 63, gw = blockIdx.x * NWAVES + (tid >> 6), nw = gridDim.x * NWAVES;
    for (int row = gw; row < S_; row += nw) {
        const u32x4* sp = (const u32x4*)(W.ERAW + (size_t)row * DM); float ss = 0.f;
#pragma unroll
        for (int i = 0; i < 8; ++i) { const u32x4 a = sp[lane + 64 * i];
            const float e0 = bf_lo(a.x), e1 = bf_hi(a.x), e2 = bf_lo(a.y), e3 = bf_hi(a.y), e4 = bf_lo(a.z), e5 = bf_hi(a.z), e6 = bf_lo(a.w), e7 = bf_hi(a.w);
            ss += e0 * e0 + e1 * e1 + e2 * e2 + e3 * e3 + e4 * e4 + e5 * e5 + e6 * e6 + e7 * e7; }
        ss = wave_sum(ss);
        if (lane == 0) W.ERSTD[row] = rsqrtf(ss * (1.0f / DM) + EPS);
    }
}

constexpr int N_PHASES = 12;
__device__ __forceinline__ Params kargs() {
#if defined(__HIP_DEVICE_COMPILE__)
    unsigned long long p = (unsigned long long)__builtin_amdgcn_kernarg_segment_ptr();
    asm volatile("" : "+s"(p));
    return *(const __attribute__((address_space(4))) Params*)p;
#else
    return Params{};
#endif
}
__device__ __forceinline__ Ptrs mkptrs(unsigned char* ws) {
    Ptrs W;
    W.Win = (bf16_t*)(ws + WS_WIN); W.Wo = (bf16_t*)(ws + WS_WO); W.Wfi = (bf16_t*)(ws + WS_WFI); W.Wfo = (bf16_t*)(ws + WS_WFO); W.Wg = (bf16_t*)(ws + WS_WG);
    W.Wple = (bf16_t*)(ws + WS_WPLE); W.Wpool = (bf16_t*)(ws + WS_WPOOL); W.Wc1k = (bf16_t*)(ws + WS_WC1K); W.Wc1v = (bf16_t*)(ws + WS_WC1V);
    W.XN = (bf16_t*)(ws + WS_XN); W.PB = (bf16_t*)(ws + WS_PB); W.Z = (bf16_t*)(ws + WS_Z); W.M = (bf16_t*)(ws + WS_M); W.KC = (bf16_t*)(ws + WS_KC); W.VC = (bf16_t*)(ws + WS_VC);
    W.MIX = (bf16_t*)(ws + WS_MIX); W.ACT = (bf16_t*)(ws + WS_ACT); W.ERAW = (bf16_t*)(ws + WS_ERAW);
    W.COS = (float*)(ws + WS_COS); W.SIN = (float*)(ws + WS_SIN); W.TAB = (float*)(ws + WS_TAB); W.G = (float*)(ws + WS_G); W.H1 = (float*)(ws + WS_H1); W.L = (float*)(ws + WS_L);
    W.OACC = (float*)(ws + WS_OACC); W.IMPP = (float*)(ws + WS_IMPP); W.IMPF = (float*)(ws + WS_IMPF); W.ERSTD = (float*)(ws + WS_ERSTD); W.BM = (unsigned*)(ws + WS_BM);
    return W;
}
__global__ void __launch_bounds__(NTHREADS, 2) fwd(Params Punused) {
    extern __shared__ __attribute__((aligned(16))) unsigned char lds_raw[];
    LAS unsigned char* lds = (LAS unsigned char*)lds_raw;
    const int tid = threadIdx.x;
    const int G = gridDim.x, bid = blockIdx.x;
    const int gw = bid * NWAVES + (tid >> 6), nw = G * NWAVES;

    if (tid < 16) ((LAS unsigned*)(lds + LDS_MISC))[tid] = 0u;
    __syncthreads();
    int lo, hi; XcdBarrier bar;
    { const Params P = kargs(); lo = P.ph_lo; hi = P.ph_hi;
      bar.bar = (unsigned*)(P.ws + WS_CTL); bar.x = 0; bar.st = (volatile LAS unsigned*)(lds + LDS_MISC);
      if (hi - lo > 1) bar = xcd_barrier_post((unsigned*)(P.ws + WS_CTL), (volatile LAS unsigned*)(lds + LDS_MISC)); }
#ifdef PH_MASK
#define IN(k) (((PH_MASK >> (k)) & 1) && lo <= (k) && (k) < hi)
#else
#define IN(k) (lo <= (k) && (k) < hi)
#endif
#define SEAM(k) do { if (IN(k) && IN((k) + 1)) xcd_barrier(bar); } while (0)
#define PHASE_VARS const Params P = kargs(); const Ptrs W = mkptrs(P.ws); (void)W;
#define ATT_ARGS att::AttnArgs AA{W.Z, W.KC, W.VC, W.G, W.L, W.OACC, W.MIX, W.BM, W.TAB};

    if (IN(0)) { PHASE_VARS REP(0) { phase_prologue(P, W, lds); } SEAM(0); }
    if (IN(1)) {
        PHASE_VARS
        pg8::GStd g{(const char*)W.XN, (const char*)W.Win, DM, DM, DM / 64}; pg8::StaticOrder S; S.init(S_ / 256, LDZ / 256, G, bid);
        pg8::EpiBf16 E{W.Z, LDZ};
        REP(1) { pg8::gemm_phase(lds, g, S, E); } SEAM(1);
    }
    if (IN(2)) {
        PHASE_VARS
        if (G > 64) {
            if (bid < 32) { pg8::GCmp g{(const char*)W.Z, (const char*)W.Wc1k, (const char*)W.Wc1v, 16 * LDZ, 4096, 64}; pg8::StaticOrder S; S.init(32, 1, 32, bid);
                pg8::EpiCmpGelu E{W.H1, W.TAB}; pg8::gemm_phase(lds, g, S, E); }
            else phase_postz(P, W, (bid - 32) * NWAVES + (tid >> 6), (G - 32) * NWAVES);
        } else {
            { pg8::GCmp g{(const char*)W.Z, (const char*)W.Wc1k, (const char*)W.Wc1v, 16 * LDZ, 4096, 64}; pg8::StaticOrder S; S.init(32, 1, G, bid);
              pg8::EpiCmpGelu E{W.H1, W.TAB}; pg8::gemm_phase(lds, g, S, E); }
            phase_postz(P, W, gw, nw);
        }
        SEAM(2);
    }
    if (IN(3)) {
        PHASE_VARS
        phase_cmpfin(P, W);
        { pg8::GPool g{(const char*)W.M, (const char*)W.Wpool, POOLW, 256, 4}; pg8::StaticOrder S; S.init(S_ / 256, 4, G, bid);
          pg8::EpiBf16Scale E{W.MIX, DM, P.pool_scale}; pg8::gemm_phase(lds, g, S, E); }
        SEAM(3);
    }
    if (IN(4)) {
        PHASE_VARS ATT_ARGS
        REP(4)
        for (int base = 0, rnd = 0; base < 1536; base += G, ++rnd) {
            int qt, g, hp;
            if (G == 256) { const int x = bid & 7, r = bid >> 3, qp = (rnd / 3) ? 63 - r : r; if (rnd >= 6) break; g = x & 3; qt = 2 * qp + (x >> 2); hp = rnd % 3; }
            else { const int Lu = base + ((rnd & 1) ? G - 1 - bid : bid); if (Lu >= 1536) continue; qt = Lu / 12; const int rem = Lu % 12; g = rem / 3; hp = rem % 3; }
            att::attn_unit<att::MODE_CMP>(AA, (LAS char*)lds, qt, g, hp);
            asm volatile("s_waitcnt vmcnt(0)" ::: "memory");
            att::attn_unit<att::MODE_WIN>(AA, (LAS char*)lds, qt, g, hp); }
        SEAM(4);
    }
    if (IN(5)) { PHASE_VARS ATT_ARGS REP(5) for (int k = gw, r = 0; k < 4096; k += nw, ++r) { const int hiT = (r + 1) * nw < 4096 ? (r + 1) * nw : 4096;
            const int task = (r & 1) ? hiT - 1 - (k - r * nw) : k; att::imp_task(AA, W.IMPP, W.IMPF, task >> 2, task & 3); } SEAM(5); }
    if (IN(6)) { PHASE_VARS REP(6) for (int task = gw; task < S_ * 4; task += nw) att::topk_task(W.IMPP, W.IMPF, W.BM, task >> 2, task & 3); SEAM(6); }
    if (IN(7)) {
        PHASE_VARS ATT_ARGS
        REP(7)
        for (int base = 0, rnd = 0; base < 1640 + G; base += G, ++rnd) {
            int ut, g;
            if (G == 256) { const int x = bid & 7, r = bid >> 3, k = rnd * 32 + ((rnd & 1) ? 31 - r : r); if (k >= 205) break; g = x & 3; ut = 409 - (2 * k + (x >> 2)); }
            else { const int Lu = base + ((rnd & 1) ? G - 1 - bid : bid); if (Lu >= 1640) continue; ut = 409 - Lu / 4; g = Lu % 4; }
            att::attn_unit<att::MODE_SLC>(AA, (LAS char*)lds, ut, g, 0); }
        SEAM(7);
    }
    if (IN(8)) {
        PHASE_VARS
        { pg8::GStd g{(const char*)W.MIX, (const char*)W.Wo, DM, DM, DM / 64}; pg8::StaticOrder S; S.init(S_ / 256, DM / 256, G, bid);
          pg8::EpiResNorm E{P.x, P.out, W.XN, P.norm2_w, (float*)(P.ws + WS_SSQ1), DM}; pg8::gemm_phase(lds, g, S, E); }
        { pg8::GStd g{(const char*)W.PB, (const char*)W.Wple, PLE, PLE, PLE / 64}; pg8::StaticOrder S; S.init(S_ / 256, DM / 256, G, bid);
          pg8::EpiBf16 E{W.ERAW, DM}; pg8::gemm_phase(lds, g, S, E); }
        SEAM(8);
    }
    if (IN(9)) {
        PHASE_VARS
        phase_erstd(W);
        pg8::GFfn g{(const char*)W.XN, (const char*)W.Wfi, DM, DM, DM / 64}; pg8::StaticOrder S; S.init(65, DFF / 128, G, bid);
        pg8::EpiFfn E{W.ACT, P.conv_w, P.conv_b, (LAS float*)(lds + LDS_XCH), (const float*)(P.ws + WS_SSQ1)}; REP(9) { pg8::gemm_phase(lds, g, S, E); } SEAM(9);
    }
    if (IN(10)) {
        PHASE_VARS
        pg8::GStd g{(const char*)W.ACT, (const char*)W.Wfo, DFF, DFF, DFF / 64}; pg8::StaticOrder S; S.init(S_ / 256, DM / 256, G, bid);
        pg8::EpiResNorm E{P.out, P.out, W.XN, P.ple_gate_norm_w, (float*)(P.ws + WS_SSQ2), DM}; pg8::gemm_phase(lds, g, S, E); SEAM(10);
    }
    if (IN(11)) {
        PHASE_VARS
        pg8::GStd g{(const char*)W.XN, (const char*)W.Wg, DM, DM, DM / 64}; pg8::StaticOrder S; S.init(S_ / 256, DM / 256, G, bid);
        pg8::EpiGate E{P.out, W.ERAW, W.ERSTD, P.ple_norm_w, (const float*)(P.ws + WS_SSQ2), DM}; pg8::gemm_phase(lds, g, S, E);
    }
#undef IN
#undef SEAM
}

extern "C" void kernel_launch(void* const* d_in, const int* in_sizes, int n_in, void* d_out, int out_size, void* d_ws, size_t ws_size, hipStream_t stream) {
    static int grid = 0;
    if (grid == 0) {
        if (n_in != 27 || in_sizes[0] != S_ * DM || out_size != S_ * DM || ws_size < WS_NEED) {
            fprintf(stderr, "kernel_launch: unexpected shapes (n_in %d, in0 %d, out %d, ws %zu < %zu); nothing launched\n", n_in, n_in > 0 ? in_sizes[0] : -1, out_size, ws_size, (size_t)WS_NEED); grid = -1; return; }
        int dev = 0, cus = 0, per_cu = 0;
        if (hipGetDevice(&dev) != hipSuccess || hipDeviceGetAttribute(&cus, hipDeviceAttributeMultiprocessorCount, dev) != hipSuccess) { grid = -1; return; }
        if (hipFuncSetAttribute((const void*)fwd, hipFuncAttributeMaxDynamicSharedMemorySize, LDS_BYTES) != hipSuccess) { fprintf(stderr, "kernel_launch: hipFuncSetAttribute failed\n"); grid = -1; return; }
        if (hipOccupancyMaxActiveBlocksPerMultiprocessor(&per_cu, (const void*)fwd, NTHREADS, LDS_BYTES) != hipSuccess || per_cu < 1) { fprintf(stderr, "kernel_launch: occupancy query says %d\n", per_cu); (void)hipGetLastError(); }
        grid = cus > 256 ? 256 : cus;
    }
    if (grid < 0) return;
    (void)hipMemsetAsync((char*)d_ws + WS_CTL, 0, CTL_BYTES, stream);
    Params P{};
    const float** fp = (const float**)&P;
    P.x = (const float*)d_in[0]; P.p = (const float*)d_in[1]; P.positions = (const int*)d_in[2]; P.norm1_w = (const float*)d_in[3]; P.w_in = (const float*)d_in[4];
    P.w_pool = (const float*)d_in[5]; P.pool_scale = (const float*)d_in[6]; P.q_norm_w = (const float*)d_in[7]; P.k_norm_cmp_w = (const float*)d_in[8];
    P.k_norm_slc_w = (const float*)d_in[9]; P.k_norm_win_w = (const float*)d_in[10]; P.cmp_pos_k = (const float*)d_in[11]; P.cmp_pos_v = (const float*)d_in[12];
    P.cmp_k_w1 = (const float*)d_in[13]; P.cmp_k_w2 = (const float*)d_in[14]; P.cmp_v_w1 = (const float*)d_in[15]; P.cmp_v_w2 = (const float*)d_in[16];
    P.w_o = (const float*)d_in[17]; P.norm2_w = (const float*)d_in[18]; P.w_ffn_in = (const float*)d_in[19]; P.conv_w = (const float*)d_in[20]; P.conv_b = (const float*)d_in[21];
    P.w_ffn_out = (const float*)d_in[22]; P.w_ple_proj = (const float*)d_in[23]; P.ple_norm_w = (const float*)d_in[24]; P.ple_gate_norm_w = (const float*)d_in[25]; P.w_ple_gate = (const float*)d_in[26];
    (void)fp;
    P.out = (float*)d_out; P.ws = (unsigned char*)d_ws;
#if MK_ONE_LAUNCH
    P.ph_lo = 0; P.ph_hi = N_PHASES;
    hipLaunchKernelGGL(fwd, dim3(grid), dim3(NTHREADS), LDS_BYTES, stream, P);
#else
    for (int ph = 0; ph < N_PHASES; ++ph) { P.ph_lo = ph; P.ph_hi = ph + 1; hipLaunchKernelGGL(fwd, dim3(grid), dim3(NTHREADS), LDS_BYTES, stream, P); }
#endif
    const hipError_t le = hipPeekAtLastError();
    if (le != hipSuccess) fprintf(stderr, "kernel_launch: launch failed: %s\n", hipGetErrorName(le));
}
```

Before: 8.207 ms.

## Merge top-k into importance phase and software-pipeline loads across phases

Folds the separate top-k phase into the importance phase, so each importance task immediately builds block masks for its 16 tokens, and removes one grid-wide seam. It also splits the attention softmax/PV step so exp of the second half interleaves with the first half's MFMAs, and prefetches output accumulators and gates before the epilogue. Next-iteration loads are prefetched in convT, rmsnorm_rows and erstd, the QK-norm/rope loads are batched, and the GELU bias load is hoisted. The extra prefetch registers may reduce occupancy, and the merged phase changes how work is balanced across waves.

```diff
diff --git a/kernel.hip b/kernel.hip
--- a/kernel.hip
+++ b/kernel.hip
@@ -283,6 +283,11 @@
     float* H; const float* bias;
     __device__ __forceinline__ void operator()(const f32x4 (&acc)[2][2][4][2], const Unit& u, int wr, int wc, int fr, int fq) const {
         const int row0 = u.pm * BM + wr * 64 + fr, col0 = wc * 32 + 4 * fq; const float* bs = bias + (u.pm >> 4) * 256;
+        f32x4 bvv[2][2];
+#pragma unroll
+        for (int bj = 0; bj < 2; ++bj)
+#pragma unroll
+            for (int n = 0; n < 2; ++n) bvv[bj][n] = *(const f32x4*)(bs + col0 + bj * HALF + n * 16);
 #pragma unroll
         for (int ai = 0; ai < 2; ++ai)
 #pragma unroll
@@ -290,7 +295,7 @@
 #pragma unroll
                 for (int bj = 0; bj < 2; ++bj)
 #pragma unroll
-                    for (int n = 0; n < 2; ++n) { const f32x4 b = *(const f32x4*)(bs + col0 + bj * HALF + n * 16); f32x4 v = acc[ai][bj][m][n] + b;
+                    for (int n = 0; n < 2; ++n) { f32x4 v = acc[ai][bj][m][n] + bvv[bj][n];
 #pragma unroll
                         for (int j = 0; j < 4; ++j) { const float xx = v[j], uu = 0.7978845608028654f * (xx + 0.044715f * xx * xx * xx); const float th = 1.0f - 2.0f / (1.0f + __expf(2.0f * uu)); v[j] = 0.5f * xx * (1.0f + th); }
                         *(f32x4*)(rowp + bj * HALF + n * 16) = v; } }
@@ -535,6 +540,35 @@
 #undef PK4
 }
 
+__device__ __forceinline__ void pack_half(const f32x16& p, bf16x8& paA, bf16x8& paB) {
+#define PK4(P, BASE, OUT) do { unsigned a0 = cvt_pk_bf16(P[BASE + 0], P[BASE + 1]), a1 = cvt_pk_bf16(P[BASE + 2], P[BASE + 3]);   \
+    unsigned b0 = cvt_pk_bf16(P[BASE + 4], P[BASE + 5]), b1 = cvt_pk_bf16(P[BASE + 6], P[BASE + 7]);                              \
+    auto r0 = __builtin_amdgcn_permlane32_swap(a0, b0, false, false); auto r1 = __builtin_amdgcn_permlane32_swap(a1, b1, false, false); \
+    u32x4 w = {r0[0], r1[0], r0[1], r1[1]}; OUT = *reinterpret_cast<bf16x8*>(&w); } while (0)
+    PK4(p, 0, paA); PK4(p, 8, paB);
+#undef PK4
+}
+template <int KS0, bool WITH_EXP>
+__device__ __forceinline__ void pv_half(f32x16* o, int vb, bf16x8 paA, bf16x8 paB, f32x16& px, float off) {
+    s16x4 L[2][4], H[2][4];
+#pragma unroll
+    for (int d0 = 0; d0 < 4; ++d0) { L[0][d0] = tr_read(vb, v_rd_off(d0, KS0, 0)); H[0][d0] = tr_read(vb, v_rd_off(d0, KS0, 1)); }
+#pragma unroll
+    for (int d0 = 0; d0 < 4; ++d0) { L[1][d0] = tr_read(vb, v_rd_off(d0, KS0 + 1, 0)); H[1][d0] = tr_read(vb, v_rd_off(d0, KS0 + 1, 1)); }
+#pragma unroll
+    for (int kk = 0; kk < 2; ++kk) {
+        const bf16x8 pa = kk == 0 ? paA : paB;
+#pragma unroll
+        for (int d0 = 0; d0 < 4; ++d0) { const s16x4 l = L[kk][d0], h = H[kk][d0];
+            if (WITH_EXP) SBAR();
+            o[d0] = __builtin_amdgcn_mfma_f32_32x32x16_bf16(pa, (bf16x8){l[0], l[1], l[2], l[3], h[0], h[1], h[2], h[3]}, o[d0], 0, 0, 0);
+            if (WITH_EXP) {
+#pragma unroll
+                for (int q = 0; q < 2; ++q) { const int r = (kk * 4 + d0) * 2 + q; px[r] = __builtin_amdgcn_exp2f(fmaf(px[r], SM_C, off)); }
+                SBAR(); }
+        }
+    }
+}
 enum { MODE_CMP = 0, MODE_WIN = 1, MODE_SLC = 2 };
 struct AttnArgs {
     const bf16_t* Z; const bf16_t* KC; const bf16_t* VC; const float* G; float* L; float* OACC; bf16_t* MIX; const unsigned* BM; const float* TAB;
@@ -599,22 +633,26 @@
         if (__any(l_any)) {
             f32x16 p0, p1;
             qkt(p0, p1, lds + buf * 32768, qr, r32, hi);
-            if (__all(l_full || !l_any)) {
-                const float off = l_any ? negBC : -1.0e30f;
-#pragma unroll
-                for (int r = 0; r < 16; ++r) { p0[r] = __builtin_amdgcn_exp2f(fmaf(p0[r], SM_C, off)); p1[r] = __builtin_amdgcn_exp2f(fmaf(p1[r], SM_C, off)); }
-            } else {
-#pragma unroll
-                for (int r = 0; r < 16; ++r) { const int k0i = kb + crow(r, hi), k1i = k0i + 32;
-                    const float e0 = __builtin_amdgcn_exp2f(fmaf(p0[r], SM_C, negBC)), e1 = __builtin_amdgcn_exp2f(fmaf(p1[r], SM_C, negBC));
-                    p0[r] = (k0i >= klo && k0i <= lhi) ? e0 : 0.f; p1[r] = (k1i >= klo && k1i <= lhi) ? e1 : 0.f; }
-            }
+            const bool uni = __all(l_full || !l_any);
+            const float off = (uni && !l_any) ? -1.0e30f : negBC;
+#pragma unroll
+            for (int r = 0; r < 16; ++r) p0[r] = __builtin_amdgcn_exp2f(fmaf(p0[r], SM_C, off));
+            if (!uni) {
+#pragma unroll
+                for (int r = 0; r < 16; ++r) { const int k0i = kb + crow(r, hi); p0[r] = (k0i >= klo && k0i <= lhi) ? p0[r] : 0.f; } }
             float ps = 0.f;
 #pragma unroll
-            for (int r = 0; r < 16; ++r) ps += p0[r] + p1[r];
+            for (int r = 0; r < 16; ++r) ps += p0[r];
+            bf16x8 pa0, pa1, pa2, pa3; pack_half(p0, pa0, pa1);
+            pv_half<0, true>(o, vb0 + buf * 32768, pa0, pa1, p1, off);
+            if (!uni) {
+#pragma unroll
+                for (int r = 0; r < 16; ++r) { const int k1i = kb + 32 + crow(r, hi); p1[r] = (k1i >= klo && k1i <= lhi) ? p1[r] : 0.f; } }
+#pragma unroll
+            for (int r = 0; r < 16; ++r) ps += p1[r];
             lsum += ps;
-            bf16x8 pa0, pa1, pa2, pa3; pack_p(p0, p1, pa0, pa1, pa2, pa3);
-            pv_d0(o, vb0 + buf * 32768, pa0, pa1, pa2, pa3);
+            pack_half(p1, pa2, pa3);
+            pv_half<2, false>(o, vb0 + buf * 32768, pa2, pa3, p1, off);
         }
         if (MODE == MODE_SLC) { if (((j + 1) & 31) == 0 && j + 1 < j1) { bmw = a.BM[((size_t)tq * 4 + g) * 8 + ((j + 1) >> 5)]; asm volatile("s_waitcnt vmcnt(0)" : "+v"(bmw) :: "memory"); } }
     }
@@ -623,20 +661,31 @@
     if (hi == 0) li_l[r32] = lsum;
     if (MODE == MODE_CMP) { if (hi == 0) a.L[(size_t)tq * NH + hq] = lsum; }
     asm volatile("s_waitcnt lgkmcnt(0)" ::: "memory");
+    float gtv[16]; f32x16 pvv[4];
 #pragma unroll
     for (int r = 0; r < 16; ++r) {
         const int orow = crow(r, hi); const float lv = li_l[orow]; const float rl = lv > 0.f ? 1.0f / lv : 0.f;
         const int t = MODE == MODE_SLC ? t0 + wid * 5 + orow / 6 : t0 + wid * 16 + (orow & 15);
         const int h = MODE == MODE_SLC ? g * HPG + orow % 6 : g * HPG + hp * 2 + (orow >> 4);
+        const bool valid = !(MODE == MODE_SLC && (orow >= 30 || t >= S_)); const int tc = valid ? t : 0;
+        gtv[r] = valid ? a.G[(size_t)tc * NGATE + h * 3 + (MODE == MODE_CMP ? 0 : (MODE == MODE_SLC ? 1 : 2))] * rl : 0.f;
+        if (MODE != MODE_CMP) { const float* oa = a.OACC + (size_t)tc * 3072 + h * HD + r32;
+#pragma unroll
+            for (int d0 = 0; d0 < 4; ++d0) pvv[d0][r] = oa[d0 * 32]; }
+    }
+#pragma unroll
+    for (int r = 0; r < 16; ++r) {
+        const int orow = crow(r, hi);
+        const int t = MODE == MODE_SLC ? t0 + wid * 5 + orow / 6 : t0 + wid * 16 + (orow & 15);
+        const int h = MODE == MODE_SLC ? g * HPG + orow % 6 : g * HPG + hp * 2 + (orow >> 4);
         if (MODE == MODE_SLC && (orow >= 30 || t >= S_)) continue;
-        const float gt = a.G[(size_t)t * NGATE + h * 3 + (MODE == MODE_CMP ? 0 : (MODE == MODE_SLC ? 1 : 2))] * rl;
         float* oa = a.OACC + (size_t)t * 3072 + h * HD + r32;
 #pragma unroll
         for (int d0 = 0; d0 < 4; ++d0) {
-            const float v = o[d0][r] * gt;
+            const float v = o[d0][r] * gtv[r];
             if (MODE == MODE_CMP) oa[d0 * 32] = v;
-            else if (MODE == MODE_WIN) oa[d0 * 32] += v;
-            else a.MIX[(size_t)t * DM + POOLW + h * HD + d0 * 32 + r32] = (bf16_t)(cvt_pk_bf16(oa[d0 * 32] + v, 0.f) & 0xffffu);
+            else if (MODE == MODE_WIN) oa[d0 * 32] = pvv[d0][r] + v;
+            else a.MIX[(size_t)t * DM + POOLW + h * HD + d0 * 32 + r32] = (bf16_t)(cvt_pk_bf16(pvv[d0][r] + v, 0.f) & 0xffffu);
         }
     }
 }
@@ -683,7 +732,12 @@
     }
 }
 
-__device__ __forceinline__ void topk_task(const float* IMPP, const float* IMPF, unsigned* BM, int t, int g) {
+__device__ __forceinline__ void topk_load(const float* IMPP, const float* IMPF, int t, int g, f32x4& pp, f32x4& ff) {
+    const int lane = threadIdx.x & 63, cur = t >> 6, jb = lane * 4;
+    pp = (f32x4){0.f, 0.f, 0.f, 0.f}; ff = pp;
+    if (cur > 15 && jb <= cur) { const size_t base = ((size_t)t * 4 + g) * 256; pp = *(const f32x4*)(IMPP + base + jb); ff = *(const f32x4*)(IMPF + base + jb); }
+}
+__device__ __forceinline__ void topk_task(const f32x4 pp, const f32x4 ff, unsigned* BM, int t, int g) {
     const int lane = threadIdx.x & 63;
     const int cur = t >> 6;
     unsigned nib = 0u;
@@ -691,12 +745,9 @@
 #pragma unroll
         for (int c = 0; c < 4; ++c) if (jb + c <= cur) nib |= 1u << c; }
     else {
-        const size_t base = ((size_t)t * 4 + g) * 256;
         const int jb = lane * 4;
         unsigned key[4];
         {
-            f32x4 pp = {0.f, 0.f, 0.f, 0.f}, ff = {0.f, 0.f, 0.f, 0.f};
-            if (jb <= cur) { pp = *(const f32x4*)(IMPP + base + jb); ff = *(const f32x4*)(IMPF + base + jb); }
             float fnext = __shfl_down(ff[0], 1);
             if (lane == 63) fnext = 0.f;
             const float v0 = pp[0] + ff[1], v1 = pp[1] + ff[2], v2 = pp[2] + ff[3], v3 = pp[3] + fnext;
@@ -740,16 +791,20 @@
 template <bool FFN_REMAP = false>
 __device__ __forceinline__ void convT(const float* __restrict__ src, int K, int N, bf16_t* __restrict__ dst, int ldd, LAS float* tile, int bid, int nb) {
     const int tid = threadIdx.x, tk = K >> 6, tn = (N + 63) >> 6, total = tk * tn;
+    const int r = tid >> 4, c4 = (tid & 15) * 4;
+    f32x4 v[2] = {{0.f, 0.f, 0.f, 0.f}, {0.f, 0.f, 0.f, 0.f}}, vn[2];
+    if (bid < total) { const int nti = bid % tn, kti = bid / tn, ng = nti * 64 + c4;
+#pragma unroll
+        for (int h = 0; h < 2; ++h) if (ng < N) v[h] = *(const f32x4*)(src + (size_t)(kti * 64 + r + h * 32) * N + ng); }
     for (int idx = bid; idx < total; idx += nb) {
         const int nti = idx % tn, kti = idx / tn;
-        const int r = tid >> 4, c4 = (tid & 15) * 4, ng = nti * 64 + c4;
-#pragma unroll
-        for (int h = 0; h < 2; ++h) {
-            f32x4 v = {0.f, 0.f, 0.f, 0.f};
-            if (ng < N) v = *(const f32x4*)(src + (size_t)(kti * 64 + r + h * 32) * N + ng);
-            LAS float* tp = tile + (r + h * 32) * 65 + c4;
-            tp[0] = v[0]; tp[1] = v[1]; tp[2] = v[2]; tp[3] = v[3];
-        }
+#pragma unroll
+        for (int h = 0; h < 2; ++h) { LAS float* tp = tile + (r + h * 32) * 65 + c4; tp[0] = v[h][0]; tp[1] = v[h][1]; tp[2] = v[h][2]; tp[3] = v[h][3]; }
+        {
+            const int nx = idx + nb; vn[0] = (f32x4){0.f, 0.f, 0.f, 0.f}; vn[1] = vn[0];
+            if (nx < total) { const int nti2 = nx % tn, kti2 = nx / tn, ng2 = nti2 * 64 + c4;
+#pragma unroll
+                for (int h = 0; h < 2; ++h) if (ng2 < N) vn[h] = *(const f32x4*)(src + (size_t)(kti2 * 64 + r + h * 32) * N + ng2); } }
         __syncthreads();
         const int n = tid >> 3, k8 = (tid & 7) * 8, ngl = nti * 64 + n;
         float e[8];
@@ -759,21 +814,31 @@
             int drow = ngl; if (FFN_REMAP) { const int up = ngl >= DFF ? 1 : 0, f = ngl - up * DFF; drow = (f >> 7) * 256 + up * 128 + (f & 127); }
             *(u32x4*)(dst + (size_t)drow * ldd + kti * 64 + k8) = w; }
         __syncthreads();
+        v[0] = vn[0]; v[1] = vn[1];
     }
 }
 __device__ __forceinline__ void rmsnorm_rows(const float* __restrict__ src, const float* __restrict__ w, bf16_t* __restrict__ dst, int rows, int gw, int nw) {
     const int lane = threadIdx.x & 63;
+    f32x4 v[16], vn[16];
+    if (gw < rows) { const f32x4* sp = (const f32x4*)(src + (size_t)gw * DM);
+#pragma unroll
+        for (int i = 0; i < 16; ++i) v[i] = sp[lane + 64 * i]; }
     for (int row = gw; row < rows; row += nw) {
-        const f32x4* sp = (const f32x4*)(src + (size_t)row * DM);
-        f32x4 v[16]; float ss = 0.f;
-#pragma unroll
-        for (int i = 0; i < 16; ++i) { v[i] = sp[lane + 64 * i]; ss += v[i][0] * v[i][0] + v[i][1] * v[i][1] + v[i][2] * v[i][2] + v[i][3] * v[i][3]; }
+        const int nr = row + nw < rows ? row + nw : row;
+        { const f32x4* sp = (const f32x4*)(src + (size_t)nr * DM);
+#pragma unroll
+          for (int i = 0; i < 16; ++i) vn[i] = sp[lane + 64 * i]; }
+        float ss = 0.f;
+#pragma unroll
+        for (int i = 0; i < 16; ++i) ss += v[i][0] * v[i][0] + v[i][1] * v[i][1] + v[i][2] * v[i][2] + v[i][3] * v[i][3];
         ss = wave_sum(ss);
         const float rstd = rsqrtf(ss * (1.0f / DM) + EPS);
 #pragma unroll
         for (int i = 0; i < 16; ++i) { const f32x4 ww = ((const f32x4*)w)[lane + 64 * i];
             u32x2 o; o.x = cvt_pk_bf16(v[i][0] * rstd * ww[0], v[i][1] * rstd * ww[1]); o.y = cvt_pk_bf16(v[i][2] * rstd * ww[2], v[i][3] * rstd * ww[3]);
             *(u32x2*)(dst + (size_t)row * DM + (lane + 64 * i) * 4) = o; }
+#pragma unroll
+        for (int i = 0; i < 16; ++i) v[i] = vn[i];
     }
 }
 
@@ -822,20 +887,23 @@
         bf16_t* zr = W.Z + (size_t)t * LDZ;
         float cs0 = 0.f, cs1 = 0.f, sn0 = 0.f, sn1 = 0.f;
         if (lane < 16) { const int i0 = (2 * lane) & 15; cs0 = W.COS[t * 16 + i0]; cs1 = W.COS[t * 16 + i0 + 1]; sn0 = W.SIN[t * 16 + i0]; sn1 = W.SIN[t * 16 + i0 + 1]; }
+        unsigned uv[32];
+#pragma unroll
+        for (int v = 0; v < 32; ++v) { const int col = v < 24 ? OFF_Q + v * HD : (v < 28 ? OFF_KV + 2 * 512 + (v - 24) * HD : OFF_KV + 4 * 512 + (v - 28) * HD);
+            uv[v] = *((const unsigned*)(zr + col) + lane); }
+        float gz0 = bf2f(zr[OFF_G + lane]), gz1 = lane < NGATE - 64 ? bf2f(zr[OFF_G + 64 + lane]) : 0.f;
+#pragma unroll
         for (int v = 0; v < 32; ++v) {
-            const int col = v < 24 ? OFF_Q + v * HD : (v < 28 ? OFF_KV + 2 * 512 + (v - 24) * HD : OFF_KV + 4 * 512 + (v - 28) * HD);
             const f32x2 ww = v < 24 ? wq : (v < 28 ? wks : wkw);
-            unsigned* ptr = (unsigned*)(zr + col) + lane;
-            const unsigned u = *ptr; const float x0 = bf_lo(u), x1 = bf_hi(u);
+            const unsigned u = uv[v]; const float x0 = bf_lo(u), x1 = bf_hi(u);
             const float ss = wave_sum(x0 * x0 + x1 * x1);
             const float rstd = rsqrtf(ss * (1.0f / HD) + EPS);
             float y0 = x0 * rstd * ww[0], y1 = x1 * rstd * ww[1];
             const float p0 = __shfl_xor(y0, 8), p1 = __shfl_xor(y1, 8);
             if (lane < 8) { y0 = y0 * cs0 - p0 * sn0; y1 = y1 * cs1 - p1 * sn1; }
             else if (lane < 16) { y0 = y0 * cs0 + p0 * sn0; y1 = y1 * cs1 + p1 * sn1; }
-            *ptr = cvt_pk_bf16(y0, y1);
-        }
-        for (int c = lane; c < NGATE; c += 64) W.G[(size_t)t * NGATE + c] = sigmoidf_(bf2f(zr[OFF_G + c]));
+            uv[v] = cvt_pk_bf16(y0, y1);
+        }
         {
             const int gi = lane >> 4, wlen = 2 << gi, c0 = lane * 16; const int cnt = (t + 1) < wlen ? (t + 1) : wlen;
             float s[16];
@@ -854,6 +922,10 @@
             o1.z = cvt_pk_bf16(s[12] * rc - cur[12], s[13] * rc - cur[13]); o1.w = cvt_pk_bf16(s[14] * rc - cur[14], s[15] * rc - cur[15]);
             *(u32x4*)(W.M + (size_t)t * POOLW + c0) = o0; *(u32x4*)(W.M + (size_t)t * POOLW + c0 + 8) = o1;
         }
+#pragma unroll
+        for (int v = 0; v < 32; ++v) { const int col = v < 24 ? OFF_Q + v * HD : (v < 28 ? OFF_KV + 2 * 512 + (v - 24) * HD : OFF_KV + 4 * 512 + (v - 28) * HD);
+            *((unsigned*)(zr + col) + lane) = uv[v]; }
+        W.G[(size_t)t * NGATE + lane] = sigmoidf_(gz0); if (lane < NGATE - 64) W.G[(size_t)t * NGATE + 64 + lane] = sigmoidf_(gz1);
     }
 }
 
@@ -881,18 +953,28 @@
 
 __device__ __forceinline__ void phase_erstd(const Ptrs& W) {
     const int tid = threadIdx.x, lane = tid & 63, gw = blockIdx.x * NWAVES + (tid >> 6), nw = gridDim.x * NWAVES;
+    u32x4 a[8], an[8];
+    if (gw < S_) { const u32x4* sp = (const u32x4*)(W.ERAW + (size_t)gw * DM);
+#pragma unroll
+        for (int i = 0; i < 8; ++i) a[i] = sp[lane + 64 * i]; }
     for (int row = gw; row < S_; row += nw) {
-        const u32x4* sp = (const u32x4*)(W.ERAW + (size_t)row * DM); float ss = 0.f;
-#pragma unroll
-        for (int i = 0; i < 8; ++i) { const u32x4 a = sp[lane + 64 * i];
-            const float e0 = bf_lo(a.x), e1 = bf_hi(a.x), e2 = bf_lo(a.y), e3 = bf_hi(a.y), e4 = bf_lo(a.z), e5 = bf_hi(a.z), e6 = bf_lo(a.w), e7 = bf_hi(a.w);
+        const int nr = row + nw < S_ ? row + nw : row;
+        { const u32x4* sp = (const u32x4*)(W.ERAW + (size_t)nr * DM);
+#pragma unroll
+          for (int i = 0; i < 8; ++i) an[i] = sp[lane + 64 * i]; }
+        float ss = 0.f;
+#pragma unroll
+        for (int i = 0; i < 8; ++i) {
+            const float e0 = bf_lo(a[i].x), e1 = bf_hi(a[i].x), e2 = bf_lo(a[i].y), e3 = bf_hi(a[i].y), e4 = bf_lo(a[i].z), e5 = bf_hi(a[i].z), e6 = bf_lo(a[i].w), e7 = bf_hi(a[i].w);
             ss += e0 * e0 + e1 * e1 + e2 * e2 + e3 * e3 + e4 * e4 + e5 * e5 + e6 * e6 + e7 * e7; }
         ss = wave_sum(ss);
         if (lane == 0) W.ERSTD[row] = rsqrtf(ss * (1.0f / DM) + EPS);
-    }
-}
-
-constexpr int N_PHASES = 12;
+#pragma unroll
+        for (int i = 0; i < 8; ++i) a[i] = an[i];
+    }
+}
+
+constexpr int N_PHASES = 11;
 __device__ __forceinline__ Params kargs() {
 #if defined(__HIP_DEVICE_COMPILE__)
     unsigned long long p = (unsigned long long)__builtin_amdgcn_kernarg_segment_ptr();
@@ -973,39 +1055,47 @@
             att::attn_unit<att::MODE_WIN>(AA, (LAS char*)lds, qt, g, hp); }
         SEAM(4);
     }
-    if (IN(5)) { PHASE_VARS ATT_ARGS REP(5) for (int k = gw, r = 0; k < 4096; k += nw, ++r) { const int hiT = (r + 1) * nw < 4096 ? (r + 1) * nw : 4096;
-            const int task = (r & 1) ? hiT - 1 - (k - r * nw) : k; att::imp_task(AA, W.IMPP, W.IMPF, task >> 2, task & 3); } SEAM(5); }
-    if (IN(6)) { PHASE_VARS REP(6) for (int task = gw; task < S_ * 4; task += nw) att::topk_task(W.IMPP, W.IMPF, W.BM, task >> 2, task & 3); SEAM(6); }
-    if (IN(7)) {
+    if (IN(5)) {
         PHASE_VARS ATT_ARGS
-        REP(7)
+        for (int k = gw, r = 0; k < 4096; k += nw, ++r) { const int hiT = (r + 1) * nw < 4096 ? (r + 1) * nw : 4096;
+            const int task = (r & 1) ? hiT - 1 - (k - r * nw) : k;
+            att::imp_task(AA, W.IMPP, W.IMPF, task >> 2, task & 3);
+            asm volatile("s_waitcnt vmcnt(0)" ::: "memory");
+            { const int tb = (task >> 2) * 16, gg = task & 3; f32x4 pp, ff, pn, fn;
+              att::topk_load(W.IMPP, W.IMPF, tb, gg, pp, ff);
+              for (int q = 0; q < 16; ++q) { att::topk_load(W.IMPP, W.IMPF, tb + (q < 15 ? q + 1 : q), gg, pn, fn); att::topk_task(pp, ff, W.BM, tb + q, gg); pp = pn; ff = fn; } } }
+        SEAM(5);
+    }
+    if (IN(6)) {
+        PHASE_VARS ATT_ARGS
+        REP(6)
         for (int base = 0, rnd = 0; base < 1640 + G; base += G, ++rnd) {
             int ut, g;
             if (G == 256) { const int x = bid & 7, r = bid >> 3, k = rnd * 32 + ((rnd & 1) ? 31 - r : r); if (k >= 205) break; g = x & 3; ut = 409 - (2 * k + (x >> 2)); }
             else { const int Lu = base + ((rnd & 1) ? G - 1 - bid : bid); if (Lu >= 1640) continue; ut = 409 - Lu / 4; g = Lu % 4; }
             att::attn_unit<att::MODE_SLC>(AA, (LAS char*)lds, ut, g, 0); }
-        SEAM(7);
-    }
-    if (IN(8)) {
+        SEAM(6);
+    }
+    if (IN(7)) {
         PHASE_VARS
         { pg8::GStd g{(const char*)W.MIX, (const char*)W.Wo, DM, DM, DM / 64}; pg8::StaticOrder S; S.init(S_ / 256, DM / 256, G, bid);
           pg8::EpiResNorm E{P.x, P.out, W.XN, P.norm2_w, (float*)(P.ws + WS_SSQ1), DM}; pg8::gemm_phase(lds, g, S, E); }
         { pg8::GStd g{(const char*)W.PB, (const char*)W.Wple, PLE, PLE, PLE / 64}; pg8::StaticOrder S; S.init(S_ / 256, DM / 256, G, bid);
           pg8::EpiBf16 E{W.ERAW, DM}; pg8::gemm_phase(lds, g, S, E); }
-        SEAM(8);
-    }
-    if (IN(9)) {
+        SEAM(7);
+    }
+    if (IN(8)) {
         PHASE_VARS
         phase_erstd(W);
         pg8::GFfn g{(const char*)W.XN, (const char*)W.Wfi, DM, DM, DM / 64}; pg8::StaticOrder S; S.init(65, DFF / 128, G, bid);
-        pg8::EpiFfn E{W.ACT, P.conv_w, P.conv_b, (LAS float*)(lds + LDS_XCH), (const float*)(P.ws + WS_SSQ1)}; REP(9) { pg8::gemm_phase(lds, g, S, E); } SEAM(9);
-    }
-    if (IN(10)) {
+        pg8::EpiFfn E{W.ACT, P.conv_w, P.conv_b, (LAS float*)(lds + LDS_XCH), (const float*)(P.ws + WS_SSQ1)}; REP(8) { pg8::gemm_phase(lds, g, S, E); } SEAM(8);
+    }
+    if (IN(9)) {
         PHASE_VARS
         pg8::GStd g{(const char*)W.ACT, (const char*)W.Wfo, DFF, DFF, DFF / 64}; pg8::StaticOrder S; S.init(S_ / 256, DM / 256, G, bid);
-        pg8::EpiResNorm E{P.out, P.out, W.XN, P.ple_gate_norm_w, (float*)(P.ws + WS_SSQ2), DM}; pg8::gemm_phase(lds, g, S, E); SEAM(10);
-    }
-    if (IN(11)) {
+        pg8::EpiResNorm E{P.out, P.out, W.XN, P.ple_gate_norm_w, (float*)(P.ws + WS_SSQ2), DM}; pg8::gemm_phase(lds, g, S, E); SEAM(9);
+    }
+    if (IN(10)) {
         PHASE_VARS
         pg8::GStd g{(const char*)W.XN, (const char*)W.Wg, DM, DM, DM / 64}; pg8::StaticOrder S; S.init(S_ / 256, DM / 256, G, bid);
         pg8::EpiGate E{P.out, W.ERAW, W.ERSTD, P.ple_norm_w, (const float*)(P.ws + WS_SSQ2), DM}; pg8::gemm_phase(lds, g, S, E);
```

Result: faster. 7.959 ms (-3.0%).
